# Optimization experiments

Hardware: AMD Instinct MI355X
Metric: run time of the kernel (lower is better)

Reference implementation:

```python
"""One inference step of a 2-layer hybrid autoregressive decoder trunk: interleaved token mixers
(layer 0: Mamba-2 SSD mixer, layer 1: causal multi-scale pooling mixer), each layer wrapped by a
macaron pair of half-step SwiGLU FFNs, pre-RMSNorm everywhere, one final RMSNorm. The same weights
serve a prompt group and a sample group.

Inputs:
  x_prompt   (BATCH, SEQ, D_MODEL)          new sequences, positions 0..SEQ-1
  x_sample   (DEC_BATCH, DEC_SEQ, D_MODEL)  new tokens at positions PAST_LEN..PAST_LEN+DEC_SEQ-1
  state_ssm  (N_SSD_LAYERS, DEC_BATCH, SSD_HEADS, SSD_HEAD_DIM, D_STATE)  SSD recurrent state
  state_conv (N_SSD_LAYERS, DEC_BATCH, CONV_W-1, CONV_DIM)  last pre-conv x/B/C rows
  state_pool (N_POOL_LAYERS, DEC_BATCH, MAX_WIN-1, D_POOL)  last pooled-input rows
  then the weights.
Returns the tuple
  (y_prompt (BATCH, SEQ, D_MODEL), y_sample (DEC_BATCH, DEC_SEQ, D_MODEL),
   new_ssm_prompt (N_SSD_LAYERS, BATCH, SSD_HEADS, SSD_HEAD_DIM, D_STATE),
   new_conv_prompt (N_SSD_LAYERS, BATCH, CONV_W-1, CONV_DIM),
   new_pool_prompt (N_POOL_LAYERS, BATCH, MAX_WIN-1, D_POOL),
   new_ssm_sample (N_SSD_LAYERS, DEC_BATCH, SSD_HEADS, SSD_HEAD_DIM, D_STATE),
   new_conv_sample (N_SSD_LAYERS, DEC_BATCH, CONV_W-1, CONV_DIM),
   new_pool_sample (N_POOL_LAYERS, DEC_BATCH, MAX_WIN-1, D_POOL)).
"""
import math
import jax, jax.numpy as jnp
from jax import lax

D_MODEL = 1024
BATCH = 8
SEQ = 2048
DEPTH = 2
DEC_BATCH = 128
DEC_SEQ = 8
PAST_LEN = 16384

D_INNER = 2 * D_MODEL
SSD_HEAD_DIM = 64
SSD_HEADS = D_INNER // SSD_HEAD_DIM
SSD_GROUPS = 8
SSD_HPG = SSD_HEADS // SSD_GROUPS
D_STATE = 128
CONV_W = 4
CONV_DIM = D_INNER + 2 * SSD_GROUPS * D_STATE
SSD_IN_DIM = D_INNER + CONV_DIM + SSD_HEADS
CHUNK = 128
POOL_WINDOWS = (2, 4, 8, 16)
N_POOL_GROUPS = len(POOL_WINDOWS)
D_POOL = D_MODEL
POOL_GROUP_DIM = D_POOL // N_POOL_GROUPS
MAX_WIN = max(POOL_WINDOWS)
D_FF = 2816
N_SSD_LAYERS = (DEPTH + 1) // 2
N_POOL_LAYERS = DEPTH // 2
EPS = 1e-6


def rmsnorm(x, g):
    xf = x.astype(jnp.float32)
    y = xf * lax.rsqrt(jnp.mean(xf * xf, axis=-1, keepdims=True) + EPS)
    return (y * g.astype(jnp.float32)).astype(x.dtype)


def swiglu(h, w_gate, w_up, w_down):
    return (jax.nn.silu(h @ w_gate) * (h @ w_up)) @ w_down


def causal_dwconv(u, buf, w, b):
    l = u.shape[1]
    ext = jnp.concatenate([buf.astype(u.dtype), u], axis=1)
    y = b
    for k in range(CONV_W):
        y = y + ext[:, k:k + l] * w[k]
    return y, ext[:, l:]


def ssd_scan(x, dt, A, Bm, Cm, h0):
    '''Chunked state-space-duality scan, exactly the per-token recurrence
    h_t = exp(dt_t A) h_{t-1} + dt_t x_t B_t^T,  y_t = C_t h_t.
    x (b,l,H,P) dt (b,l,H) A (H,) Bm/Cm (b,l,G,N) h0 (b,H,P,N). Returns y (b,l,H,P) f32, h_final.'''
    f32 = jnp.float32
    bsz, l = x.shape[:2]
    q = min(CHUNK, l)
    nc = -(-l // q)
    pad = nc * q - l
    if pad:
        padw = lambda a: jnp.pad(a, [(0, 0), (0, pad)] + [(0, 0)] * (a.ndim - 2))
        x, dt, Bm, Cm = padw(x), padw(dt), padw(Bm), padw(Cm)
    xc = x.reshape(bsz, nc, q, SSD_GROUPS, SSD_HPG, SSD_HEAD_DIM).astype(f32)
    dtc = dt.reshape(bsz, nc, q, SSD_GROUPS, SSD_HPG).astype(f32)
    Bc = Bm.reshape(bsz, nc, q, SSD_GROUPS, D_STATE).astype(f32)
    Cc = Cm.reshape(bsz, nc, q, SSD_GROUPS, D_STATE).astype(f32)
    a_cum = jnp.cumsum(dtc * A.reshape(SSD_GROUPS, SSD_HPG), axis=2)
    seg = a_cum[:, :, :, None] - a_cum[:, :, None]
    tril = jnp.tril(jnp.ones((q, q), dtype=bool))[:, :, None, None]
    decay = jnp.exp(jnp.where(tril, seg, -jnp.inf))
    xdt = xc * dtc[..., None]
    cb = jnp.einsum('bclgn,bcsgn->bclsg', Cc, Bc)
    y_diag = jnp.einsum('bclsgr,bcsgrp->bclgrp', cb[..., None] * decay, xdt)
    decay_end = jnp.exp(a_cum[:, :, -1:] - a_cum)
    chunk_states = jnp.einsum('bcsgn,bcsgr,bcsgrp->bcgrpn', Bc, decay_end, xdt)
    chunk_decay = jnp.exp(a_cum[:, :, -1])

    def step(h, inp):
        st, dec = inp
        return h * dec[..., None, None] + st, h

    h_init = h0.reshape(bsz, SSD_GROUPS, SSD_HPG, SSD_HEAD_DIM, D_STATE).astype(f32)
    h_final, h_starts = lax.scan(step, h_init,
                                 (jnp.moveaxis(chunk_states, 1, 0), jnp.moveaxis(chunk_decay, 1, 0)))
    h_starts = jnp.moveaxis(h_starts, 0, 1)
    y_off = jnp.einsum('bclgn,bclgr,bcgrpn->bclgrp', Cc, jnp.exp(a_cum), h_starts)
    y = (y_diag + y_off).reshape(bsz, nc * q, SSD_HEADS, SSD_HEAD_DIM)[:, :l]
    return y, h_final.reshape(bsz, SSD_HEADS, SSD_HEAD_DIM, D_STATE)


def ssd_mixer(h, ssm0, conv0, w_in, conv_w, conv_b, dt_bias, a_log, d_skip, norm_g, w_out):
    f32 = jnp.float32
    bsz, l, _ = h.shape
    proj = h @ w_in
    z, xbc, dt_raw = jnp.split(proj, [D_INNER, D_INNER + CONV_DIM], axis=-1)
    xbc, conv_new = causal_dwconv(xbc, conv0, conv_w, conv_b)
    xbc = jax.nn.silu(xbc)
    xs, Bm, Cm = jnp.split(xbc, [D_INNER, D_INNER + SSD_GROUPS * D_STATE], axis=-1)
    xs = xs.reshape(bsz, l, SSD_HEADS, SSD_HEAD_DIM)
    Bm = Bm.reshape(bsz, l, SSD_GROUPS, D_STATE)
    Cm = Cm.reshape(bsz, l, SSD_GROUPS, D_STATE)
    dt = jax.nn.softplus((dt_raw + dt_bias).astype(f32))
    A = -jnp.exp(a_log.astype(f32))
    y, ssm_new = ssd_scan(xs, dt, A, Bm, Cm, ssm0)
    y = y + d_skip.astype(f32)[:, None] * xs.astype(f32)
    y = y.reshape(bsz, l, D_INNER) * jax.nn.silu(z.astype(f32))
    yg = y.reshape(bsz, l, SSD_GROUPS, D_INNER // SSD_GROUPS)
    yg = yg * lax.rsqrt(jnp.mean(yg * yg, axis=-1, keepdims=True) + EPS)
    y = (yg.reshape(bsz, l, D_INNER) * norm_g.astype(f32)).astype(h.dtype)
    return y @ w_out, ssm_new.astype(ssm0.dtype), conv_new.astype(conv0.dtype)


def pool_mixer(h, buf, pos0, w_in, w_group, scale, w_out):
    '''Per channel group k: trailing mean over POOL_WINDOWS[k] positions (clipped at the sequence
    start, dividing by the number of valid rows) minus the token, then a per-group linear map,
    per-channel scale, output projection.'''
    f32 = jnp.float32
    bsz, l, _ = h.shape
    u = h @ w_in
    ext = jnp.concatenate([buf.astype(u.dtype), u], axis=1)
    cs = jnp.cumsum(ext.astype(f32), axis=1)
    cs = jnp.concatenate([jnp.zeros((bsz, 1, D_POOL), f32), cs], axis=1)
    end = cs[:, MAX_WIN:MAX_WIN + l]
    pos = (pos0 + jnp.arange(l)).astype(f32)
    outs = []
    for k, w in enumerate(POOL_WINDOWS):
        sl = slice(k * POOL_GROUP_DIM, (k + 1) * POOL_GROUP_DIM)
        count = jnp.minimum(jnp.float32(w), pos + 1.0)[None, :, None]
        mean = (end[..., sl] - cs[:, MAX_WIN - w:MAX_WIN - w + l, sl]) / count
        outs.append(mean - u[..., sl].astype(f32))
    mixed = jnp.stack(outs, axis=2).astype(u.dtype)
    mixed = jnp.einsum('blgc,gcd->blgd', mixed, w_group).reshape(bsz, l, D_POOL)
    return (mixed * scale) @ w_out, ext[:, l:].astype(buf.dtype)


def trunk(x, ssm_st, conv_st, pool_st, pos0,
          ffn_norm, ffn_w_gate, ffn_w_up, ffn_w_down, mix_norm,
          ssd_w_in, ssd_conv_w, ssd_conv_b, ssd_dt_bias, ssd_a_log, ssd_d, ssd_norm, ssd_w_out,
          pool_w_in, pool_w_group, pool_scale, pool_w_out, final_norm):
    new_ssm, new_conv, new_pool = [], [], []
    for i in range(DEPTH):
        x = x + 0.5 * swiglu(rmsnorm(x, ffn_norm[i, 0]), ffn_w_gate[i, 0], ffn_w_up[i, 0], ffn_w_down[i, 0])
        h = rmsnorm(x, mix_norm[i])
        j = i // 2
        if i % 2 == 0:
            m, s_new, c_new = ssd_mixer(h, ssm_st[j], conv_st[j], ssd_w_in[j], ssd_conv_w[j], ssd_conv_b[j],
                                        ssd_dt_bias[j], ssd_a_log[j], ssd_d[j], ssd_norm[j], ssd_w_out[j])
            new_ssm.append(s_new)
            new_conv.append(c_new)
        else:
            m, p_new = pool_mixer(h, pool_st[j], pos0, pool_w_in[j], pool_w_group[j], pool_scale[j], pool_w_out[j])
            new_pool.append(p_new)
        x = x + m
        x = x + 0.5 * swiglu(rmsnorm(x, ffn_norm[i, 1]), ffn_w_gate[i, 1], ffn_w_up[i, 1], ffn_w_down[i, 1])
    return rmsnorm(x, final_norm), jnp.stack(new_ssm), jnp.stack(new_conv), jnp.stack(new_pool)


def setup_inputs(seed: int = 0) -> dict:
    key = jax.random.key(seed)
    ks = jax.random.split(key, 24)
    f32 = jnp.float32

    def nrm(k, shape, scale):
        return jax.random.normal(k, shape, f32) * scale

    dt0 = jnp.exp(jax.random.uniform(ks[13], (N_SSD_LAYERS, SSD_HEADS), f32, math.log(1e-3), math.log(0.1)))
    return {
        'x_prompt': nrm(ks[0], (BATCH, SEQ, D_MODEL), 1.0),
        'x_sample': nrm(ks[1], (DEC_BATCH, DEC_SEQ, D_MODEL), 1.0),
        'state_ssm': nrm(ks[2], (N_SSD_LAYERS, DEC_BATCH, SSD_HEADS, SSD_HEAD_DIM, D_STATE), 0.1),
        'state_conv': nrm(ks[3], (N_SSD_LAYERS, DEC_BATCH, CONV_W - 1, CONV_DIM), 1.0),
        'state_pool': nrm(ks[4], (N_POOL_LAYERS, DEC_BATCH, MAX_WIN - 1, D_POOL), 1.0),
        'ffn_norm': 1.0 + nrm(ks[5], (DEPTH, 2, D_MODEL), 0.02),
        'ffn_w_gate': nrm(ks[6], (DEPTH, 2, D_MODEL, D_FF), D_MODEL ** -0.5),
        'ffn_w_up': nrm(ks[7], (DEPTH, 2, D_MODEL, D_FF), D_MODEL ** -0.5),
        'ffn_w_down': nrm(ks[8], (DEPTH, 2, D_FF, D_MODEL), D_FF ** -0.5),
        'mix_norm': 1.0 + nrm(ks[9], (DEPTH, D_MODEL), 0.02),
        'ssd_w_in': nrm(ks[10], (N_SSD_LAYERS, D_MODEL, SSD_IN_DIM), D_MODEL ** -0.5),
        'ssd_conv_w': nrm(ks[11], (N_SSD_LAYERS, CONV_W, CONV_DIM), CONV_W ** -0.5),
        'ssd_conv_b': nrm(ks[12], (N_SSD_LAYERS, CONV_DIM), 0.02),
        'ssd_dt_bias': dt0 + jnp.log(-jnp.expm1(-dt0)),
        'ssd_a_log': jnp.log(jax.random.uniform(ks[14], (N_SSD_LAYERS, SSD_HEADS), f32, 1.0, 16.0)),
        'ssd_d': 1.0 + nrm(ks[15], (N_SSD_LAYERS, SSD_HEADS), 0.1),
        'ssd_norm': 1.0 + nrm(ks[16], (N_SSD_LAYERS, D_INNER), 0.02),
        'ssd_w_out': nrm(ks[17], (N_SSD_LAYERS, D_INNER, D_MODEL), D_INNER ** -0.5),
        'pool_w_in': nrm(ks[18], (N_POOL_LAYERS, D_MODEL, D_POOL), D_MODEL ** -0.5),
        'pool_w_group': nrm(ks[19], (N_POOL_LAYERS, N_POOL_GROUPS, POOL_GROUP_DIM, POOL_GROUP_DIM), POOL_GROUP_DIM ** -0.5),
        'pool_scale': 1.0 + nrm(ks[20], (N_POOL_LAYERS, D_POOL), 0.1),
        'pool_w_out': nrm(ks[21], (N_POOL_LAYERS, D_POOL, D_MODEL), D_POOL ** -0.5),
        'final_norm': 1.0 + nrm(ks[22], (D_MODEL,), 0.02),
    }


def reference(x_prompt, x_sample, state_ssm, state_conv, state_pool,
              ffn_norm, ffn_w_gate, ffn_w_up, ffn_w_down, mix_norm,
              ssd_w_in, ssd_conv_w, ssd_conv_b, ssd_dt_bias, ssd_a_log, ssd_d, ssd_norm, ssd_w_out,
              pool_w_in, pool_w_group, pool_scale, pool_w_out, final_norm):
    bp = x_prompt.shape[0]
    ssm0 = jnp.zeros((N_SSD_LAYERS, bp, SSD_HEADS, SSD_HEAD_DIM, D_STATE), state_ssm.dtype)
    conv0 = jnp.zeros((N_SSD_LAYERS, bp, CONV_W - 1, CONV_DIM), state_conv.dtype)
    pool0 = jnp.zeros((N_POOL_LAYERS, bp, MAX_WIN - 1, D_POOL), state_pool.dtype)
    y_prompt, ssm_p, conv_p, pool_p = trunk(
        x_prompt, ssm0, conv0, pool0, 0,
        ffn_norm, ffn_w_gate, ffn_w_up, ffn_w_down, mix_norm,
        ssd_w_in, ssd_conv_w, ssd_conv_b, ssd_dt_bias, ssd_a_log, ssd_d, ssd_norm, ssd_w_out,
        pool_w_in, pool_w_group, pool_scale, pool_w_out, final_norm)
    y_sample, ssm_s, conv_s, pool_s = trunk(
        x_sample, state_ssm, state_conv, state_pool, PAST_LEN,
        ffn_norm, ffn_w_gate, ffn_w_up, ffn_w_down, mix_norm,
        ssd_w_in, ssd_conv_w, ssd_conv_b, ssd_dt_bias, ssd_a_log, ssd_d, ssd_norm, ssd_w_out,
        pool_w_in, pool_w_group, pool_scale, pool_w_out, final_norm)
    return (y_prompt, y_sample, ssm_p, conv_p, pool_p, ssm_s, conv_s, pool_s)
```

## Files before the change

kernel.hip:

```cpp
#include <hip/hip_runtime.h>
#include <hip/hip_cooperative_groups.h>
#include <cstdio>
namespace cg = cooperative_groups;

#define LAS __attribute__((address_space(3)))
typedef unsigned short bf16_t;
typedef short bf16x8 __attribute__((ext_vector_type(8)));
typedef float f32x4 __attribute__((ext_vector_type(4)));
typedef unsigned u32x4 __attribute__((ext_vector_type(4)));
typedef unsigned u32x2 __attribute__((ext_vector_type(2)));

constexpr int MP = 16384, MS = 1024, MT = MP + MS;
constexpr int DM = 1024, FF = 2816, DI = 2048, NPROJ = 6144, NINP = 6400, NIN = 6176;
constexpr float EPS = 1e-6f;
constexpr int NTHR = 512;
constexpr int LDS_BYTES = 131072;

constexpr size_t WS_WGU = 0;
constexpr size_t WS_WD = WS_WGU + (size_t)4 * 5632 * 1024 * 2;
constexpr size_t WS_WIN = WS_WD + (size_t)4 * 1024 * 2816 * 2;
constexpr size_t WS_WOUT = WS_WIN + (size_t)NINP * 1024 * 2;
constexpr size_t WS_WPIN = WS_WOUT + (size_t)1024 * 2048 * 2;
constexpr size_t WS_WPG = WS_WPIN + (size_t)1024 * 1024 * 2;
constexpr size_t WS_WPOUT = WS_WPG + (size_t)1024 * 256 * 2;
constexpr size_t WS_XRES = WS_WPOUT + (size_t)1024 * 1024 * 2;
constexpr size_t WS_XB = WS_XRES + (size_t)MT * 1024 * 4;
constexpr size_t WS_SSQ = WS_XB + (size_t)MT * 1024 * 2;
constexpr size_t WS_YSS = WS_SSQ + (size_t)MT * 16 * 4;
constexpr size_t WS_DT = WS_YSS + (size_t)MT * 64 * 4;
constexpr size_t WS_YG = WS_DT + (size_t)MT * 32 * 4;
constexpr size_t WS_R1 = WS_YG + (size_t)MT * 2048 * 2;
constexpr size_t WS_END = WS_R1 + (size_t)MT * NPROJ * 2;

constexpr size_t O_Y = 0;
constexpr size_t O_SSMP = (size_t)MT * 1024;
constexpr size_t O_CONVP = O_SSMP + (size_t)8 * 32 * 64 * 128;
constexpr size_t O_POOLP = O_CONVP + (size_t)8 * 3 * 4096;
constexpr size_t O_SSMS = O_POOLP + (size_t)8 * 15 * 1024;
constexpr size_t O_CONVS = O_SSMS + (size_t)128 * 32 * 64 * 128;
constexpr size_t O_POOLS = O_CONVS + (size_t)128 * 3 * 4096;

struct Args { const float* in[23]; float* out; unsigned char* ws; };
typedef const __attribute__((address_space(4))) Args* KArgs;
__device__ __forceinline__ KArgs kargs() { KArgs p = (KArgs)__builtin_amdgcn_kernarg_segment_ptr(); asm volatile("" : "+s"(p)); return p; }

__device__ __forceinline__ unsigned f2bf(float f) { unsigned u = __float_as_uint(f); u += 0x7FFFu + ((u >> 16) & 1u); return u >> 16; }
__device__ __forceinline__ unsigned pk2(float lo, float hi) { return f2bf(lo) | (f2bf(hi) << 16); }
__device__ __forceinline__ unsigned cvt_pk_bf16(float lo, float hi) { unsigned r; asm volatile("v_cvt_pk_bf16_f32 %0, %1, %2" : "=v"(r) : "v"(lo), "v"(hi)); return r; }
__device__ __forceinline__ float bflo(unsigned w) { return __uint_as_float(w << 16); }
__device__ __forceinline__ float bfhi(unsigned w) { return __uint_as_float(w & 0xffff0000u); }
__device__ __forceinline__ float bf1(bf16_t v) { return __uint_as_float(((unsigned)v) << 16); }
__device__ __forceinline__ float silu_f(float v) { return v / (1.0f + __expf(-v)); }
__device__ __forceinline__ float wave_sum(float v) {
#pragma unroll
    for (int o = 1; o < 64; o <<= 1) v += __shfl_xor(v, o);
    return v;
}
#define LDS_WAIT() asm volatile("s_waitcnt lgkmcnt(0)" ::: "memory")

constexpr int BM = 256, BK = 64, HALF = 128, HTB = HALF * BK * 2, NXCD = 8, WGM = 8;
__device__ __forceinline__ int lds_byte(int r, int c) { const int st = (r >> 4) * 2 + (c >> 5), rr = r & 15, cc = c & 31, ob = rr * 64 + cc * 2; return st * 1024 + (ob ^ (((ob >> 9) & 1) << 5)); }
__device__ __forceinline__ void stage_rc(int b, int& R, int& C) { const int st = b / 1024, sb = b % 1024, swz = sb ^ (((sb >> 9) & 1) << 5); R = (st >> 1) * 16 + swz / 64; C = (st & 1) * 32 + (swz % 64) / 2; }
__device__ __forceinline__ int perm32(int rho) { const int n = rho >> 4, i = rho & 15; return 8 * (i >> 2) + 4 * n + (i & 3); }

struct Unit { int pm, pn; };
struct Order {
    int nM, nN, nwg, G, c;
    __device__ __forceinline__ void init(int nM_, int nN_, int G_, int c_) { nM = nM_; nN = nN_; nwg = nM * nN; G = G_; c = c_; }
    __device__ __forceinline__ bool next(int i, Unit& u) const {
        const long L = (long)i * G + c; if (L >= nwg) return false;
        int wgid = (int)L; { const int q = nwg / NXCD, r = nwg % NXCD, xcd = wgid % NXCD, off = wgid / NXCD; wgid = (xcd < r ? xcd * (q + 1) : r * (q + 1) + (xcd - r) * q) + off; }
        const int nig = WGM * nN, gid = wgid / nig, fm = gid * WGM, gsz = (nM - fm) < WGM ? (nM - fm) : WGM;
        u.pm = fm + ((wgid % nig) % gsz); u.pn = (wgid % nig) / gsz; return true;
    }
};

template <class Epi>
__device__ __forceinline__ void gemm_phase(LAS unsigned char* lds, const bf16_t* A, int lda, int a_pn_off, const bf16_t* Bt, int K, const Order& S, const Epi& E) {
    int tid_ = threadIdx.x; asm volatile("" : "+v"(tid_));
    const int tid = tid_, wid = __builtin_amdgcn_readfirstlane(tid >> 6), lane = tid & 63, wr = wid >> 2, wc = wid & 3, fr = lane & 15, fq = lane >> 4;
    const int nt = K / BK;
    unsigned voffA[2], voffB[2];
#pragma unroll
    for (int i = 0; i < 2; ++i) { int R, C; stage_rc(tid * 16 + i * 8192, R, C); const int Rb = Epi::PERM ? ((R & ~31) + perm32(R & 31)) : R;
        voffA[i] = (unsigned)(R * lda + C) * 2u; voffB[i] = (unsigned)(Rb * K + C) * 2u; }
    const size_t kstep = (size_t)(BK * 2);
    const size_t hstepA = (size_t)HALF * lda * 2, hstepB = (size_t)HALF * K * 2;
    const size_t tstepA = 2 * hstepA, tstepB = 2 * hstepB;
    const unsigned ldsw = (unsigned)wid * 1024u;
    const int aoff = lds_byte(wr * 64 + fr, fq * 8), boff = lds_byte(wc * 32 + fr, fq * 8);
#define PG8_SA(b, h) (((b) * 2 + (h)) * HTB)
#define PG8_SB(b, h) ((4 + (b) * 2 + (h)) * HTB)
#define PG8_STAGE(bufoff, gbase, voff) do { _Pragma("unroll") for (int _i = 0; _i < 2; ++_i) \
        __builtin_amdgcn_global_load_lds((const unsigned*)((const char*)(gbase) + (voff)[_i]), (LAS unsigned*)(lds + (bufoff) + ldsw + _i * 8192), 16, 0, 0); } while (0)
#define PG8_LDA(dst, b, h) do { _Pragma("unroll") for (int m = 0; m < 4; ++m) _Pragma("unroll") for (int k = 0; k < 2; ++k) dst[m][k] = *(const LAS bf16x8*)(lds + PG8_SA(b, h) + aoff + m * 2048 + k * 1024); } while (0)
#define PG8_LDB(dst, b, h) do { _Pragma("unroll") for (int n = 0; n < 2; ++n) _Pragma("unroll") for (int k = 0; k < 2; ++k) dst[n][k] = *(const LAS bf16x8*)(lds + PG8_SB(b, h) + boff + n * 2048 + k * 1024); } while (0)
#define PG8_MMA(ai, bj, At, Bt_) do { __builtin_amdgcn_s_setprio(1); _Pragma("unroll") for (int m = 0; m < 4; ++m) _Pragma("unroll") for (int n = 0; n < 2; ++n) _Pragma("unroll") for (int k = 0; k < 2; ++k) \
        acc[ai][bj][m][n] = __builtin_amdgcn_mfma_f32_16x16x32_bf16(Bt_[n][k], At[m][k], acc[ai][bj][m][n], 0, 0, 0); __builtin_amdgcn_s_setprio(0); } while (0)
#define PG8_WAIT_V(n) asm volatile("s_waitcnt vmcnt(" #n ")" ::: "memory")
#define PG8_WAIT_L(n) asm volatile("s_waitcnt lgkmcnt(" #n ")" ::: "memory")
#define PG8_BAR __builtin_amdgcn_s_barrier()
#define PG8_SCHED __builtin_amdgcn_sched_barrier(0)
    Unit cur, nxt; int ui = 0;
    if (!S.next(0, cur)) return;
    f32x4 acc[2][2][4][2];
#pragma unroll
    for (int a = 0; a < 2; ++a)
#pragma unroll
        for (int b = 0; b < 2; ++b)
#pragma unroll
            for (int m = 0; m < 4; ++m)
#pragma unroll
                for (int n = 0; n < 2; ++n) acc[a][b][m][n] = (f32x4){0.f, 0.f, 0.f, 0.f};
    bf16x8 At[4][2], B0[2][2], B1[2][2];
    const char* cA = (const char*)A + (size_t)cur.pm * tstepA + (size_t)cur.pn * a_pn_off * 2; const char* cB = (const char*)Bt + (size_t)cur.pn * tstepB;
    PG8_STAGE(PG8_SB(0, 0), cB, voffB); PG8_STAGE(PG8_SA(0, 0), cA, voffA); PG8_STAGE(PG8_SB(0, 1), cB + hstepB, voffB); PG8_STAGE(PG8_SA(0, 1), cA + hstepA, voffA);
    if (wr == 1) PG8_BAR;
    PG8_WAIT_V(4); PG8_BAR;
    PG8_STAGE(PG8_SB(1, 0), cB + kstep, voffB); PG8_STAGE(PG8_SA(1, 0), cA + kstep, voffA); PG8_STAGE(PG8_SB(1, 1), cB + hstepB + kstep, voffB);
    PG8_WAIT_V(6); PG8_BAR;
    for (;;) {
        const bool has_next = S.next(ui + 1, nxt);
        const char* nA = has_next ? (const char*)A + (size_t)nxt.pm * tstepA + (size_t)nxt.pn * a_pn_off * 2 : cA; const char* nB = has_next ? (const char*)Bt + (size_t)nxt.pn * tstepB : cB;
        for (int t = 0; t < nt; t += 2) {
            const bool last = (t == nt - 2);
            const char* a1 = cA + (size_t)(t + 1) * kstep;
            const char* a2 = last ? nA : cA + (size_t)(t + 2) * kstep; const char* b2 = last ? nB : cB + (size_t)(t + 2) * kstep;
            const char* a3 = a2 + kstep; const char* b3 = b2 + kstep;
            PG8_LDB(B0, 0, 0); PG8_SCHED; PG8_LDA(At, 0, 0); PG8_STAGE(PG8_SA(1, 1), a1 + hstepA, voffA);
            PG8_WAIT_L(8); PG8_BAR; PG8_WAIT_L(0); PG8_MMA(0, 0, At, B0); PG8_BAR; PG8_SCHED;
            PG8_LDB(B1, 0, 1); PG8_STAGE(PG8_SB(0, 0), b2, voffB);
            PG8_BAR; PG8_WAIT_L(0); PG8_MMA(0, 1, At, B1); PG8_BAR;
            PG8_LDA(At, 0, 1); PG8_STAGE(PG8_SA(0, 0), a2, voffA);
            PG8_BAR; PG8_WAIT_L(0); PG8_MMA(1, 0, At, B0); PG8_BAR; PG8_SCHED;
            PG8_STAGE(PG8_SB(0, 1), b2 + hstepB, voffB);
            PG8_WAIT_V(6); PG8_BAR; PG8_MMA(1, 1, At, B1); PG8_BAR;
            PG8_LDB(B0, 1, 0); PG8_SCHED; PG8_LDA(At, 1, 0); PG8_STAGE(PG8_SA(0, 1), a2 + hstepA, voffA);
            PG8_WAIT_L(8); PG8_BAR; PG8_WAIT_L(0); PG8_MMA(0, 0, At, B0); PG8_BAR; PG8_SCHED;
            PG8_LDB(B1, 1, 1); PG8_STAGE(PG8_SB(1, 0), b3, voffB);
            PG8_BAR; PG8_WAIT_L(0); PG8_MMA(0, 1, At, B1); PG8_BAR;
            PG8_LDA(At, 1, 1); PG8_STAGE(PG8_SA(1, 0), a3, voffA);
            PG8_BAR; PG8_WAIT_L(0); PG8_MMA(1, 0, At, B0); PG8_BAR; PG8_SCHED;
            PG8_STAGE(PG8_SB(1, 1), b3 + hstepB, voffB);
            PG8_WAIT_V(6); PG8_BAR; PG8_MMA(1, 1, At, B1); PG8_BAR;
        }
        E(acc, cur, wr, wc, fr, fq);
        if (!has_next) break;
#pragma unroll
        for (int a = 0; a < 2; ++a)
#pragma unroll
            for (int b = 0; b < 2; ++b)
#pragma unroll
                for (int m = 0; m < 4; ++m)
#pragma unroll
                    for (int n = 0; n < 2; ++n) acc[a][b][m][n] = (f32x4){0.f, 0.f, 0.f, 0.f};
        cur = nxt; cA = nA; cB = nB; ++ui;
    }
    PG8_WAIT_V(0);
    if (wr == 0) PG8_BAR;
    PG8_BAR;
#undef PG8_SA
#undef PG8_SB
#undef PG8_STAGE
#undef PG8_LDA
#undef PG8_LDB
#undef PG8_MMA
#undef PG8_WAIT_V
#undef PG8_WAIT_L
#undef PG8_BAR
#undef PG8_SCHED
}

__device__ __forceinline__ float row_rstd(const float* ssq, int r, int fq) {
    const f32x4 q = *(const f32x4*)(ssq + (size_t)r * 16 + fq * 4);
    float s = (q[0] + q[1]) + (q[2] + q[3]);
    s += __shfl_xor(s, 16); s += __shfl_xor(s, 32);
    return rsqrtf(s * (1.0f / 1024.0f) + EPS);
}

struct EpiSwiGLU {
    static constexpr bool PERM = true;
    bf16_t* act; const float* ssq;
    __device__ __forceinline__ void operator()(const f32x4 (&acc)[2][2][4][2], const Unit& u, int wr, int wc, int fr, int fq) const {
        const int row0 = u.pm * BM + wr * 64 + fr, col0 = u.pn * 128 + wc * 32 + 8 * fq;
#pragma unroll
        for (int ai = 0; ai < 2; ++ai)
#pragma unroll
            for (int m = 0; m < 4; ++m) {
                const int r = row0 + ai * HALF + m * 16;
                const float rs = row_rstd(ssq, r, fq);
                float o[8];
#pragma unroll
                for (int n = 0; n < 2; ++n)
#pragma unroll
                    for (int j = 0; j < 4; ++j) { const float g = acc[ai][0][m][n][j] * rs, uu = acc[ai][1][m][n][j] * rs; o[n * 4 + j] = silu_f(g) * uu; }
                u32x4 w; w.x = cvt_pk_bf16(o[0], o[1]); w.y = cvt_pk_bf16(o[2], o[3]); w.z = cvt_pk_bf16(o[4], o[5]); w.w = cvt_pk_bf16(o[6], o[7]);
                *(u32x4*)(act + (size_t)r * FF + col0) = w;
            }
    }
};

struct EpiResid {
    static constexpr bool PERM = false;
    const float* rin0; const float* rin1; float* rout; bf16_t* xb; float* ssq; float scale;
    __device__ __forceinline__ void operator()(const f32x4 (&acc)[2][2][4][2], const Unit& u, int wr, int wc, int fr, int fq) const {
        const float* rin = (u.pm < 64) ? rin0 : rin1;
        const int row0 = u.pm * BM + wr * 64 + fr, col0 = u.pn * BM + wc * 32 + 4 * fq;
#pragma unroll
        for (int ai = 0; ai < 2; ++ai)
#pragma unroll
            for (int m = 0; m < 4; ++m) {
                const int r = row0 + ai * HALF + m * 16; const size_t off = (size_t)r * DM + col0; float ss = 0.f;
#pragma unroll
                for (int bj = 0; bj < 2; ++bj)
#pragma unroll
                    for (int n = 0; n < 2; ++n) {
                        const size_t c = off + bj * HALF + n * 16;
                        const f32x4 b = *(const f32x4*)(rin + c);
                        const f32x4 o = b + acc[ai][bj][m][n] * scale;
                        *(f32x4*)(rout + c) = o;
                        u32x2 w; w.x = cvt_pk_bf16(o[0], o[1]); w.y = cvt_pk_bf16(o[2], o[3]);
                        *(u32x2*)(xb + c) = w;
                        ss += (o[0] * o[0] + o[1] * o[1]) + (o[2] * o[2] + o[3] * o[3]);
                    }
                ss += __shfl_xor(ss, 16); ss += __shfl_xor(ss, 32);
                if (fq == 0) ssq[(size_t)r * 16 + u.pn * 4 + wc] = ss;
            }
    }
};

struct EpiProj {
    static constexpr bool PERM = true;
    bf16_t* proj; float* dtraw; const float* ssq; float* convp; float* convs;
    __device__ __forceinline__ void operator()(const f32x4 (&acc)[2][2][4][2], const Unit& u, int wr, int wc, int fr, int fq) const {
        const int row0 = u.pm * BM + wr * 64 + fr, cb = u.pn * BM + wc * 32 + 8 * fq;
#pragma unroll
        for (int ai = 0; ai < 2; ++ai)
#pragma unroll
            for (int m = 0; m < 4; ++m) {
                const int r = row0 + ai * HALF + m * 16;
                const float rs = row_rstd(ssq, r, fq);
                float* cdst = nullptr;
                if (r < MP) { const int t = r & 2047; if (t >= 2045) cdst = convp + ((size_t)(r >> 11) * 3 + (t - 2045)) * 4096; }
                else { const int q = r - MP, t = q & 7; if (t >= 5) cdst = convs + ((size_t)(q >> 3) * 3 + (t - 5)) * 4096; }
#pragma unroll
                for (int bj = 0; bj < 2; ++bj) {
                    const int c0 = cb + bj * HALF;
                    const f32x4 v0 = acc[ai][bj][m][0] * rs, v1 = acc[ai][bj][m][1] * rs;
                    if (c0 < NPROJ) {
                        u32x4 w; w.x = cvt_pk_bf16(v0[0], v0[1]); w.y = cvt_pk_bf16(v0[2], v0[3]); w.z = cvt_pk_bf16(v1[0], v1[1]); w.w = cvt_pk_bf16(v1[2], v1[3]);
                        *(u32x4*)(proj + (size_t)r * NPROJ + c0) = w;
                        if (c0 >= 2048 && cdst) { *(f32x4*)(cdst + (c0 - 2048)) = v0; *(f32x4*)(cdst + (c0 - 2048) + 4) = v1; }
                    } else if (c0 < NIN) {
                        float* d = dtraw + (size_t)r * 32 + (c0 - NPROJ);
                        *(f32x4*)d = v0; *(f32x4*)(d + 4) = v1;
                    }
                }
            }
    }
};

struct EpiPoolIn {
    static constexpr bool PERM = true;
    bf16_t* ub; const float* ssq; float* poolp; float* pools;
    __device__ __forceinline__ void operator()(const f32x4 (&acc)[2][2][4][2], const Unit& u, int wr, int wc, int fr, int fq) const {
        const int row0 = u.pm * BM + wr * 64 + fr, cb = u.pn * BM + wc * 32 + 8 * fq;
#pragma unroll
        for (int ai = 0; ai < 2; ++ai)
#pragma unroll
            for (int m = 0; m < 4; ++m) {
                const int r = row0 + ai * HALF + m * 16;
                const float rs = row_rstd(ssq, r, fq);
                float* pdst = nullptr;
                if (r < MP) { const int t = r & 2047; if (t >= 2033) pdst = poolp + ((size_t)(r >> 11) * 15 + (t - 2033)) * 1024; }
                else { const int q = r - MP, t = q & 7; pdst = pools + ((size_t)(q >> 3) * 15 + 7 + t) * 1024; }
#pragma unroll
                for (int bj = 0; bj < 2; ++bj) {
                    const int c0 = cb + bj * HALF;
                    const f32x4 v0 = acc[ai][bj][m][0] * rs, v1 = acc[ai][bj][m][1] * rs;
                    u32x4 w; w.x = cvt_pk_bf16(v0[0], v0[1]); w.y = cvt_pk_bf16(v0[2], v0[3]); w.z = cvt_pk_bf16(v1[0], v1[1]); w.w = cvt_pk_bf16(v1[2], v1[3]);
                    *(u32x4*)(ub + (size_t)r * DM + c0) = w;
                    if (pdst) { *(f32x4*)(pdst + c0) = v0; *(f32x4*)(pdst + c0 + 4) = v1; }
                }
            }
    }
};

struct EpiBf16 {
    static constexpr bool PERM = true;
    bf16_t* O; int ldc;
    __device__ __forceinline__ void operator()(const f32x4 (&acc)[2][2][4][2], const Unit& u, int wr, int wc, int fr, int fq) const {
        const int row0 = u.pm * BM + wr * 64 + fr, cb = u.pn * BM + wc * 32 + 8 * fq;
#pragma unroll
        for (int ai = 0; ai < 2; ++ai)
#pragma unroll
            for (int m = 0; m < 4; ++m) {
                const int r = row0 + ai * HALF + m * 16;
#pragma unroll
                for (int bj = 0; bj < 2; ++bj) {
                    const f32x4 v0 = acc[ai][bj][m][0], v1 = acc[ai][bj][m][1];
                    u32x4 w; w.x = cvt_pk_bf16(v0[0], v0[1]); w.y = cvt_pk_bf16(v0[2], v0[3]); w.z = cvt_pk_bf16(v1[0], v1[1]); w.w = cvt_pk_bf16(v1[2], v1[3]);
                    *(u32x4*)(O + (size_t)r * ldc + cb + bj * HALF) = w;
                }
            }
    }
};

__device__ __forceinline__ void transpose_item(const float* W, int ldw, const float* kscale, bf16_t* WT, int K, int k0, int n0, int drow0, LAS float* scr, int lane) {
#pragma unroll 8
    for (int i = 0; i < 32; ++i) { const int kk = 2 * i + (lane >> 5); float v = W[(size_t)(k0 + kk) * ldw + n0 + (lane & 31)]; if (kscale) v *= kscale[k0 + kk]; scr[kk * 33 + (lane & 31)] = v; }
    LDS_WAIT(); asm volatile("" ::: "memory");
    const int c = lane & 7;
#pragma unroll
    for (int j = 0; j < 4; ++j) { const int n = (lane >> 3) + 8 * j; const LAS float* s = scr + (8 * c) * 33 + n;
        u32x4 o; o.x = pk2(s[0 * 33], s[1 * 33]); o.y = pk2(s[2 * 33], s[3 * 33]); o.z = pk2(s[4 * 33], s[5 * 33]); o.w = pk2(s[6 * 33], s[7 * 33]);
        *(u32x4*)(WT + (size_t)(drow0 + n) * K + k0 + 8 * c) = o; }
    LDS_WAIT(); asm volatile("" ::: "memory");
}

__device__ __forceinline__ void phase_prep(LAS unsigned char* lds, int G, int bid) {
    const KArgs ap = kargs();
#define a (*ap)
    int tid_ = threadIdx.x; asm volatile("" : "+v"(tid_));
    const int tid = tid_, lane = tid & 63, wave = tid >> 6;
    LAS float* scr = (LAS float*)(lds + wave * 8448);
    const int gw = bid * 8 + wave, NGW = G * 8;
    unsigned char* ws = a.ws;
    constexpr int I_FF = 1408, N_FF = 12 * I_FF, I_IN = 16 * 193, I_OUT = 32 * 32, I_PIN = 512, I_PG = 128, I_POUT = 512;
    constexpr int NITEMS = N_FF + I_IN + I_OUT + I_PIN + I_PG + I_POUT;
    for (int it = gw; it < NITEMS; it += NGW) {
        int r = it;
        if (r < N_FF) {
            const int mat = r / I_FF, rr = r % I_FF, type = mat >> 2, f = mat & 3;
            if (type < 2) {
                const int kb = rr / 88, nb = rr % 88, n0 = nb * 32;
                const float* W = (type == 0 ? a.in[6] : a.in[7]) + (size_t)f * 1024 * 2816;
                transpose_item(W, 2816, a.in[5] + f * 1024, (bf16_t*)(ws + WS_WGU) + (size_t)f * 5632 * 1024, 1024, kb * 64, n0, (n0 >> 7) * 256 + (n0 & 127) + type * 128, scr, lane);
            } else {
                const int kb = rr / 32, nb = rr % 32;
                transpose_item(a.in[8] + (size_t)f * 2816 * 1024, 1024, nullptr, (bf16_t*)(ws + WS_WD) + (size_t)f * 1024 * 2816, 2816, kb * 64, nb * 32, nb * 32, scr, lane);
            }
            continue;
        }
        r -= N_FF;
        if (r < I_IN) { const int kb = r / 193, nb = r % 193; transpose_item(a.in[10], NIN, a.in[9], (bf16_t*)(ws + WS_WIN), 1024, kb * 64, nb * 32, nb * 32, scr, lane); continue; }
        r -= I_IN;
        if (r < I_OUT) { const int kb = r / 32, nb = r % 32; transpose_item(a.in[17], 1024, a.in[16], (bf16_t*)(ws + WS_WOUT), 2048, kb * 64, nb * 32, nb * 32, scr, lane); continue; }
        r -= I_OUT;
        if (r < I_PIN) { const int kb = r / 32, nb = r % 32; transpose_item(a.in[18], 1024, a.in[9] + 1024, (bf16_t*)(ws + WS_WPIN), 1024, kb * 64, nb * 32, nb * 32, scr, lane); continue; }
        r -= I_PIN;
        if (r < I_PG) { const int g = r >> 5, rr = r & 31, kb = rr >> 3, nb = rr & 7; transpose_item(a.in[19] + (size_t)g * 65536, 256, nullptr, (bf16_t*)(ws + WS_WPG), 256, kb * 64, nb * 32, g * 256 + nb * 32, scr, lane); continue; }
        r -= I_PG;
        { const int kb = r / 32, nb = r % 32; transpose_item(a.in[21], 1024, a.in[20], (bf16_t*)(ws + WS_WPOUT), 1024, kb * 64, nb * 32, nb * 32, scr, lane); }
    }
    {
        u32x4* z = (u32x4*)((bf16_t*)(ws + WS_WIN) + (size_t)NIN * 1024);
        const int nz = (NINP - NIN) * 1024 / 8;
        for (int i = bid * NTHR + tid; i < nz; i += G * NTHR) z[i] = (u32x4){0u, 0u, 0u, 0u};
    }
    bf16_t* xb = (bf16_t*)(ws + WS_XB); float* ssq = (float*)(ws + WS_SSQ);
    for (int row = gw; row < MT; row += NGW) {
        const float* xr = (row < MP) ? a.in[0] + (size_t)row * DM : a.in[1] + (size_t)(row - MP) * DM;
        float s = 0.f;
#pragma unroll
        for (int j = 0; j < 4; ++j) {
            const f32x4 v = *(const f32x4*)(xr + 4 * lane + 256 * j);
            s += (v[0] * v[0] + v[1] * v[1]) + (v[2] * v[2] + v[3] * v[3]);
            u32x2 w; w.x = cvt_pk_bf16(v[0], v[1]); w.y = cvt_pk_bf16(v[2], v[3]);
            *(u32x2*)(xb + (size_t)row * DM + 4 * lane + 256 * j) = w;
        }
        s = wave_sum(s);
        if (lane < 16) ssq[(size_t)row * 16 + lane] = (lane == 0) ? s : 0.f;
    }
#undef a
}

constexpr int SX = 72, SW = 136;
constexpr int L_XT = 0;
constexpr int L_BS = L_XT + 64 * SX * 2;
constexpr int L_CS = L_BS + 64 * SW * 2;
constexpr int L_BWT = L_CS + 64 * SW * 2;
constexpr int L_LS = L_BWT + 128 * SX * 2;
constexpr int L_HB = L_LS + 64 * SX * 2;
constexpr int L_ZS = L_HB + 64 * SW * 2;
constexpr int L_DT = L_ZS + 64 * SX * 2;
constexpr int L_AC = L_DT + 256;
constexpr int L_SCAN_END = L_AC + 256;
static_assert(L_SCAN_END <= LDS_BYTES, "scan LDS");

__device__ __forceinline__ f32x4 mfma16(bf16x8 a, bf16x8 b, f32x4 c) { return __builtin_amdgcn_mfma_f32_16x16x32_bf16(a, b, c, 0, 0, 0); }

__device__ __forceinline__ void unpack8(const u32x4 w, float (&o)[8]) {
    o[0] = bflo(w.x); o[1] = bfhi(w.x); o[2] = bflo(w.y); o[3] = bfhi(w.y); o[4] = bflo(w.z); o[5] = bfhi(w.z); o[6] = bflo(w.w); o[7] = bfhi(w.w);
}

__device__ __forceinline__ void scan_prompt_item(LAS unsigned char* lds, int b, int h) {
    const KArgs ap = kargs();
#define a (*ap)
    int tid_ = threadIdx.x; asm volatile("" : "+v"(tid_));
    const int tid = tid_, lane = tid & 63, w = __builtin_amdgcn_readfirstlane(tid >> 6), fr = lane & 15, fq = lane >> 4;
    const int g = h >> 2;
    unsigned char* ws = a.ws;
    const bf16_t* proj = (const bf16_t*)(ws + WS_R1);
    const float* dtraw = (const float*)(ws + WS_DT);
    bf16_t* yg = (bf16_t*)(ws + WS_YG); float* yss = (float*)(ws + WS_YSS);
    const int r0 = b * 2048;
    const float dtb = a.in[13][h], Ah = -__expf(a.in[14][h]), Dh = a.in[15][h];
    LAS bf16_t* XT = (LAS bf16_t*)(lds + L_XT); LAS bf16_t* BS = (LAS bf16_t*)(lds + L_BS); LAS bf16_t* CS = (LAS bf16_t*)(lds + L_CS);
    LAS bf16_t* BWT = (LAS bf16_t*)(lds + L_BWT); LAS bf16_t* LS = (LAS bf16_t*)(lds + L_LS); LAS bf16_t* HB = (LAS bf16_t*)(lds + L_HB);
    LAS bf16_t* ZS = (LAS bf16_t*)(lds + L_ZS); LAS float* DTS = (LAS float*)(lds + L_DT); LAS float* ACS = (LAS float*)(lds + L_AC);
    const int cgi = tid % 40, seg = tid / 40, s0 = seg * 6;
    const bool conv_on = (s0 < 64);
    const int colbase = (cgi < 8) ? (2048 + h * 64 + cgi * 8) : (cgi < 24) ? (4096 + g * 128 + (cgi - 8) * 8) : (5120 + g * 128 + (cgi - 24) * 8);
    float cw[4][8], cbias[8];
    {
        const float* cwp = a.in[11] + (colbase - 2048); const float* cbp = a.in[12] + (colbase - 2048);
#pragma unroll
        for (int k = 0; k < 4; ++k)
#pragma unroll
            for (int e = 0; e < 8; ++e) cw[k][e] = cwp[k * 4096 + e];
#pragma unroll
        for (int e = 0; e < 8; ++e) cbias[e] = cbp[e];
    }
    for (int i = tid; i < 64 * SW / 2; i += NTHR) ((LAS unsigned*)HB)[i] = 0u;
    f32x4 hacc[4];
#pragma unroll
    for (int q = 0; q < 4; ++q) hacc[q] = (f32x4){0.f, 0.f, 0.f, 0.f};

#pragma unroll 1
    for (int c = 0; c < 32; ++c) {
        const int t0 = c * 64;
        float dtl, acl, wgt;
        {
            const float v = dtraw[(size_t)(r0 + t0 + lane) * 32 + h] + dtb;
            dtl = (v > 20.f) ? v : log1pf(__expf(v));
            float s = dtl * Ah;
#pragma unroll
            for (int o = 1; o < 64; o <<= 1) { const float n = __shfl_up(s, o); if (lane >= o) s += n; }
            acl = s;
            const float tot = __shfl(s, 63);
            wgt = dtl * __expf(tot - acl);
            if (w == 0) { DTS[lane] = dtl; ACS[lane] = acl; }
        }
        {
            const int s = tid >> 3, q = tid & 7;
            const u32x4 zv = *(const u32x4*)(proj + (size_t)(r0 + t0 + s) * NPROJ + h * 64 + q * 8);
            *(LAS u32x4*)(ZS + s * SX + q * 8) = zv;
        }
        float wsh[6];
#pragma unroll
        for (int e = 0; e < 6; ++e) { const int si = s0 + e; wsh[e] = __shfl(wgt, si < 64 ? si : 63); }
        if (conv_on) {
            u32x4 rows[9];
#pragma unroll
            for (int i = 0; i < 9; ++i) {
                const int t = t0 + s0 - 3 + i;
                const int tc = t < 0 ? 0 : (t > 2047 ? 2047 : t);
                u32x4 v = *(const u32x4*)(proj + (size_t)(r0 + tc) * NPROJ + colbase);
                if (t < 0) v = (u32x4){0u, 0u, 0u, 0u};
                rows[i] = v;
            }
            float p0[8], p1[8], p2[8];
            unpack8(rows[0], p0); unpack8(rows[1], p1); unpack8(rows[2], p2);
#pragma unroll
            for (int e = 0; e < 6; ++e) {
                const int s = s0 + e;
                float cur[8]; unpack8(rows[3 + e], cur);
                if (s < 64) {
                    float y[8];
#pragma unroll
                    for (int k = 0; k < 8; ++k) { const float v = cbias[k] + cw[0][k] * p0[k] + cw[1][k] * p1[k] + cw[2][k] * p2[k] + cw[3][k] * cur[k]; y[k] = silu_f(v); }
                    if (cgi < 8) {
#pragma unroll
                        for (int k = 0; k < 8; ++k) XT[(cgi * 8 + k) * SX + s] = (bf16_t)f2bf(y[k]);
                    } else if (cgi < 24) {
                        const int n0 = (cgi - 8) * 8;
                        u32x4 pk; pk.x = pk2(y[0], y[1]); pk.y = pk2(y[2], y[3]); pk.z = pk2(y[4], y[5]); pk.w = pk2(y[6], y[7]);
                        *(LAS u32x4*)(BS + s * SW + n0) = pk;
                        const float ws_ = wsh[e];
#pragma unroll
                        for (int k = 0; k < 8; ++k) BWT[(n0 + k) * SX + s] = (bf16_t)f2bf(y[k] * ws_);
                    } else {
                        const int n0 = (cgi - 24) * 8;
                        u32x4 pk; pk.x = pk2(y[0], y[1]); pk.y = pk2(y[2], y[3]); pk.z = pk2(y[4], y[5]); pk.w = pk2(y[6], y[7]);
                        *(LAS u32x4*)(CS + s * SW + n0) = pk;
                    }
                }
#pragma unroll
                for (int k = 0; k < 8; ++k) { p0[k] = p1[k]; p1[k] = p2[k]; p2[k] = cur[k]; }
            }
        }
        __syncthreads();
        {
            const int lt = w >> 1;
#pragma unroll
            for (int q = 0; q < 2; ++q) {
                const int st = (w & 1) * 2 + q;
                f32x4 acc = (f32x4){0.f, 0.f, 0.f, 0.f};
                if (st <= lt) {
#pragma unroll
                    for (int kk = 0; kk < 4; ++kk) {
                        const bf16x8 av = *(const LAS bf16x8*)(CS + (lt * 16 + fr) * SW + kk * 32 + fq * 8);
                        const bf16x8 bv = *(const LAS bf16x8*)(BS + (st * 16 + fr) * SW + kk * 32 + fq * 8);
                        acc = mfma16(av, bv, acc);
                    }
                }
                const int s = st * 16 + fr; const float acs = ACS[s], dts = DTS[s];
#pragma unroll
                for (int j = 0; j < 4; ++j) {
                    const int l = lt * 16 + fq * 4 + j;
                    const float v = (s <= l) ? acc[j] * __expf(ACS[l] - acs) * dts : 0.f;
                    LS[l * SX + s] = (bf16_t)f2bf(v);
                }
            }
        }
        __syncthreads();
        {
            const int lt = w >> 1; float ssr[4] = {0.f, 0.f, 0.f, 0.f};
#pragma unroll
            for (int q = 0; q < 2; ++q) {
                const int pt = (w & 1) * 2 + q;
                f32x4 a1 = (f32x4){0.f, 0.f, 0.f, 0.f}, a2 = (f32x4){0.f, 0.f, 0.f, 0.f};
#pragma unroll
                for (int kk = 0; kk < 2; ++kk) {
                    const bf16x8 av = *(const LAS bf16x8*)(LS + (lt * 16 + fr) * SX + kk * 32 + fq * 8);
                    const bf16x8 bv = *(const LAS bf16x8*)(XT + (pt * 16 + fr) * SX + kk * 32 + fq * 8);
                    a1 = mfma16(av, bv, a1);
                }
#pragma unroll
                for (int kk = 0; kk < 4; ++kk) {
                    const bf16x8 av = *(const LAS bf16x8*)(CS + (lt * 16 + fr) * SW + kk * 32 + fq * 8);
                    const bf16x8 bv = *(const LAS bf16x8*)(HB + (pt * 16 + fr) * SW + kk * 32 + fq * 8);
                    a2 = mfma16(av, bv, a2);
                }
                const int p = pt * 16 + fr, l0 = lt * 16 + fq * 4;
                const u32x2 xw = *(const LAS u32x2*)(XT + p * SX + l0);
                const float xv[4] = {bflo(xw.x), bfhi(xw.x), bflo(xw.y), bfhi(xw.y)};
#pragma unroll
                for (int j = 0; j < 4; ++j) {
                    const int l = l0 + j;
                    const float y = a1[j] + __expf(ACS[l]) * a2[j] + Dh * xv[j];
                    const float z = bf1(ZS[l * SX + p]);
                    const float yv = y * silu_f(z);
                    yg[(size_t)(r0 + t0 + l) * DI + h * 64 + p] = (bf16_t)f2bf(yv);
                    ssr[j] += yv * yv;
                }
            }
#pragma unroll
            for (int j = 0; j < 4; ++j) {
                float s = ssr[j];
                s += __shfl_xor(s, 1); s += __shfl_xor(s, 2); s += __shfl_xor(s, 4); s += __shfl_xor(s, 8);
                if (fr == 0) yss[(size_t)(r0 + t0 + lt * 16 + fq * 4 + j) * 64 + h * 2 + (w & 1)] = s;
            }
        }
        {
            const int pt = w >> 1; const float dec = __expf(ACS[63]);
#pragma unroll
            for (int q = 0; q < 4; ++q) {
                const int nt = (w & 1) * 4 + q;
                hacc[q] = hacc[q] * dec;
#pragma unroll
                for (int kk = 0; kk < 2; ++kk) {
                    const bf16x8 av = *(const LAS bf16x8*)(XT + (pt * 16 + fr) * SX + kk * 32 + fq * 8);
                    const bf16x8 bv = *(const LAS bf16x8*)(BWT + (nt * 16 + fr) * SX + kk * 32 + fq * 8);
                    hacc[q] = mfma16(av, bv, hacc[q]);
                }
            }
        }
        __syncthreads();
        {
            const int pt = w >> 1;
#pragma unroll
            for (int q = 0; q < 4; ++q) {
                const int n = ((w & 1) * 4 + q) * 16 + fr;
#pragma unroll
                for (int j = 0; j < 4; ++j) HB[(pt * 16 + fq * 4 + j) * SW + n] = (bf16_t)f2bf(hacc[q][j]);
            }
        }
    }
    {
        float* so = a.out + O_SSMP + (size_t)(b * 32 + h) * 64 * 128;
        const int pt = w >> 1;
#pragma unroll
        for (int q = 0; q < 4; ++q) {
            const int n = ((w & 1) * 4 + q) * 16 + fr;
#pragma unroll
            for (int j = 0; j < 4; ++j) so[(size_t)(pt * 16 + fq * 4 + j) * 128 + n] = hacc[q][j];
        }
    }
#undef a
}

constexpr int LS_X = 0, LS_B = LS_X + 8 * 64 * 4, LS_C = LS_B + 8 * 128 * 4, LS_DT = LS_C + 8 * 128 * 4, LS_Y = LS_DT + 64, LS_END = LS_Y + 8 * 64 * 4;
__device__ __forceinline__ void scan_sample_item(LAS unsigned char* lds, int b, int h) {
    const KArgs ap = kargs();
#define a (*ap)
    int tid_ = threadIdx.x; asm volatile("" : "+v"(tid_));
    const int tid = tid_, lane = tid & 63, w = tid >> 6;
    const int g = h >> 2;
    unsigned char* ws = a.ws;
    const bf16_t* proj = (const bf16_t*)(ws + WS_R1);
    const float* dtraw = (const float*)(ws + WS_DT);
    bf16_t* yg = (bf16_t*)(ws + WS_YG); float* yss = (float*)(ws + WS_YSS);
    const int r0 = MP + b * 8;
    const float Ah = -__expf(a.in[14][h]), Dh = a.in[15][h];
    LAS float* XS = (LAS float*)(lds + LS_X); LAS float* BSs = (LAS float*)(lds + LS_B); LAS float* CSs = (LAS float*)(lds + LS_C);
    LAS float* DTs = (LAS float*)(lds + LS_DT); LAS float* YS = (LAS float*)(lds + LS_Y);
    const int p = tid >> 3, nb = (tid & 7) * 16;
    const float* hin = a.in[2] + ((size_t)(b * 32 + h) * 64 + p) * 128 + nb;
    f32x4 hs[4];
#pragma unroll
    for (int i = 0; i < 4; ++i) hs[i] = *(const f32x4*)(hin + 4 * i);
    if (tid < 320) {
        const int col = (tid < 64) ? (2048 + h * 64 + tid) : (tid < 192) ? (4096 + g * 128 + (tid - 64)) : (5120 + g * 128 + (tid - 192));
        const int ch = col - 2048;
        const float w0 = a.in[11][ch], w1 = a.in[11][4096 + ch], w2 = a.in[11][8192 + ch], w3 = a.in[11][12288 + ch], bb = a.in[12][ch];
        const float* cs = a.in[3] + (size_t)b * 3 * 4096 + ch;
        float q0 = cs[0], q1 = cs[4096], q2 = cs[8192];
        LAS float* dst = (tid < 64) ? (XS + tid) : (tid < 192) ? (BSs + (tid - 64)) : (CSs + (tid - 192));
        const int dstride = (tid < 64) ? 64 : 128;
#pragma unroll
        for (int t = 0; t < 8; ++t) {
            const float cur = bf1(proj[(size_t)(r0 + t) * NPROJ + col]);
            const float v = bb + w0 * q0 + w1 * q1 + w2 * q2 + w3 * cur;
            dst[t * dstride] = silu_f(v);
            q0 = q1; q1 = q2; q2 = cur;
        }
    } else if (tid < 328) {
        const int t = tid - 320;
        const float v = dtraw[(size_t)(r0 + t) * 32 + h] + a.in[13][h];
        DTs[t] = (v > 20.f) ? v : log1pf(__expf(v));
    }
    __syncthreads();
#pragma unroll
    for (int t = 0; t < 8; ++t) {
        const float dt = DTs[t], dec = __expf(dt * Ah), xv = XS[t * 64 + p] * dt;
        float yp = 0.f;
#pragma unroll
        for (int i = 0; i < 4; ++i) {
            const f32x4 bv = *(const LAS f32x4*)(BSs + t * 128 + nb + 4 * i);
            const f32x4 cv = *(const LAS f32x4*)(CSs + t * 128 + nb + 4 * i);
            hs[i] = hs[i] * dec + bv * xv;
            yp += (hs[i][0] * cv[0] + hs[i][1] * cv[1]) + (hs[i][2] * cv[2] + hs[i][3] * cv[3]);
        }
        yp += __shfl_xor(yp, 1); yp += __shfl_xor(yp, 2); yp += __shfl_xor(yp, 4);
        if ((tid & 7) == 0) YS[t * 64 + p] = yp;
    }
    {
        float* so = a.out + O_SSMS + ((size_t)(b * 32 + h) * 64 + p) * 128 + nb;
#pragma unroll
        for (int i = 0; i < 4; ++i) *(f32x4*)(so + 4 * i) = hs[i];
    }
    __syncthreads();
    {
        const int t = w;
        const float y = YS[t * 64 + lane] + Dh * XS[t * 64 + lane];
        const float z = bf1(proj[(size_t)(r0 + t) * NPROJ + h * 64 + lane]);
        const float yv = y * silu_f(z);
        yg[(size_t)(r0 + t) * DI + h * 64 + lane] = (bf16_t)f2bf(yv);
        const float s = wave_sum(yv * yv);
        if (lane < 2) yss[(size_t)(r0 + t) * 64 + h * 2 + lane] = (lane == 0) ? s : 0.f;
    }
#undef a
}

__device__ __forceinline__ void phase_scan(LAS unsigned char* lds, int G, int bid) {
    for (int it = bid; it < 256; it += G) { __syncthreads(); scan_prompt_item(lds, it >> 5, it & 31); }
    for (int it = bid; it < 4096; it += G) { __syncthreads(); scan_sample_item(lds, it >> 5, it & 31); }
}

__device__ __forceinline__ void phase_ynorm(int G, int bid) {
    const KArgs ap = kargs();
#define a (*ap)
    bf16_t* yg = (bf16_t*)(a.ws + WS_YG); const float* yss = (const float*)(a.ws + WS_YSS);
    const int total = MT * 256;
    int tid_ = threadIdx.x; asm volatile("" : "+v"(tid_));
    for (int idx = bid * NTHR + tid_; idx < total; idx += G * NTHR) {
        const int r = idx >> 8, cc = idx & 255, g = cc >> 5;
        const f32x4 s0 = *(const f32x4*)(yss + (size_t)r * 64 + g * 8), s1 = *(const f32x4*)(yss + (size_t)r * 64 + g * 8 + 4);
        const float ss = ((s0[0] + s0[1]) + (s0[2] + s0[3])) + ((s1[0] + s1[1]) + (s1[2] + s1[3]));
        const float rs = rsqrtf(ss * (1.0f / 256.0f) + EPS);
        u32x4* ptr = (u32x4*)(yg + (size_t)r * DI + cc * 8);
        const u32x4 v = *ptr; float f[8]; unpack8(v, f);
        u32x4 o; o.x = cvt_pk_bf16(f[0] * rs, f[1] * rs); o.y = cvt_pk_bf16(f[2] * rs, f[3] * rs); o.z = cvt_pk_bf16(f[4] * rs, f[5] * rs); o.w = cvt_pk_bf16(f[6] * rs, f[7] * rs);
        *ptr = o;
    }
#undef a
}

__device__ __forceinline__ void phase_poolstats(int G, int bid) {
    const KArgs ap = kargs();
#define a (*ap)
    const bf16_t* ub = (const bf16_t*)(a.ws + WS_R1);
    bf16_t* mixed = (bf16_t*)(a.ws + WS_R1 + (size_t)MT * DM * 2);
    const float* spool = a.in[4];
    const int total = MT * 128;
    int tid_ = threadIdx.x; asm volatile("" : "+v"(tid_));
    for (int idx = bid * NTHR + tid_; idx < total; idx += G * NTHR) {
        const int r = idx >> 7, cc = idx & 127, c0 = cc * 8, k = cc >> 5, wlen = 2 << k;
        float sum[8] = {0.f, 0.f, 0.f, 0.f, 0.f, 0.f, 0.f, 0.f}; float own[8]; float cnt;
        {
            const u32x4 v = *(const u32x4*)(ub + (size_t)r * DM + c0); unpack8(v, own);
        }
        if (r < MP) {
            const int t = r & 2047; const int n = (t + 1 < wlen) ? (t + 1) : wlen; cnt = (float)n;
            for (int i = 0; i < n; ++i) { const u32x4 v = *(const u32x4*)(ub + (size_t)(r - i) * DM + c0); float f[8]; unpack8(v, f);
#pragma unroll
                for (int e = 0; e < 8; ++e) sum[e] += f[e]; }
        } else {
            const int q = r - MP, bb = q >> 3, t = q & 7; cnt = (float)wlen;
            for (int i = 0; i < wlen; ++i) {
                const int e_ = 15 + t - i;
                if (e_ >= 15) { const u32x4 v = *(const u32x4*)(ub + (size_t)(MP + bb * 8 + (e_ - 15)) * DM + c0); float f[8]; unpack8(v, f);
#pragma unroll
                    for (int e = 0; e < 8; ++e) sum[e] += f[e]; }
                else { const float* sp = spool + ((size_t)bb * 15 + e_) * 1024 + c0; const f32x4 v0 = *(const f32x4*)sp, v1 = *(const f32x4*)(sp + 4);
#pragma unroll
                    for (int e = 0; e < 4; ++e) { sum[e] += v0[e]; sum[4 + e] += v1[e]; } }
            }
        }
        const float inv = 1.0f / cnt;
        u32x4 o; o.x = cvt_pk_bf16(sum[0] * inv - own[0], sum[1] * inv - own[1]); o.y = cvt_pk_bf16(sum[2] * inv - own[2], sum[3] * inv - own[3]);
        o.z = cvt_pk_bf16(sum[4] * inv - own[4], sum[5] * inv - own[5]); o.w = cvt_pk_bf16(sum[6] * inv - own[6], sum[7] * inv - own[7]);
        *(u32x4*)(mixed + (size_t)r * DM + c0) = o;
    }
    float* pools = a.out + O_POOLS;
    const int tot2 = 128 * 7 * 256;
    for (int idx = bid * NTHR + tid_; idx < tot2; idx += G * NTHR) {
        const int c4 = idx & 255, j = (idx >> 8) % 7, bb = idx / (7 * 256);
        *(f32x4*)(pools + ((size_t)bb * 15 + j) * 1024 + c4 * 4) = *(const f32x4*)(spool + ((size_t)bb * 15 + 8 + j) * 1024 + c4 * 4);
    }
#undef a
}

__device__ __forceinline__ void phase_final(int G, int bid) {
    const KArgs ap = kargs();
#define a (*ap)
    const float* xres = (const float*)(a.ws + WS_XRES); const float* ssq = (const float*)(a.ws + WS_SSQ); const float* gn = a.in[22];
    float* y = a.out + O_Y;
    const int total = MT * 256;
    int tid_ = threadIdx.x; asm volatile("" : "+v"(tid_));
    for (int idx = bid * NTHR + tid_; idx < total; idx += G * NTHR) {
        const int r = idx >> 8, c4 = idx & 255;
        const float* sp = ssq + (size_t)r * 16;
        const f32x4 q0 = *(const f32x4*)sp, q1 = *(const f32x4*)(sp + 4), q2 = *(const f32x4*)(sp + 8), q3 = *(const f32x4*)(sp + 12);
        const float ss = (((q0[0] + q0[1]) + (q0[2] + q0[3])) + ((q1[0] + q1[1]) + (q1[2] + q1[3]))) + (((q2[0] + q2[1]) + (q2[2] + q2[3])) + ((q3[0] + q3[1]) + (q3[2] + q3[3])));
        const float rs = rsqrtf(ss * (1.0f / 1024.0f) + EPS);
        const f32x4 v = *(const f32x4*)(xres + (size_t)r * DM + c4 * 4), gg = *(const f32x4*)(gn + c4 * 4);
        *(f32x4*)(y + (size_t)r * DM + c4 * 4) = v * rs * gg;
    }
#undef a
}

__device__ __forceinline__ void run_ffn_up(LAS unsigned char* lds, int f, int G, int bid) {
    const KArgs ap = kargs(); unsigned char* ws = ap->ws;
    EpiSwiGLU e; e.act = (bf16_t*)(ws + WS_R1); e.ssq = (const float*)(ws + WS_SSQ);
    Order S; S.init(MT / BM, 5632 / BM, G, bid);
    gemm_phase(lds, (const bf16_t*)(ws + WS_XB), DM, 0, (const bf16_t*)(ws + WS_WGU) + (size_t)f * 5632 * 1024, DM, S, e);
}
__device__ __forceinline__ void run_resid(LAS unsigned char* lds, int which, int f, int G, int bid) {
    const KArgs ap = kargs(); unsigned char* ws = ap->ws;
    float* xres = (float*)(ws + WS_XRES);
    EpiResid e; e.rin0 = xres; e.rin1 = xres; e.rout = xres; e.xb = (bf16_t*)(ws + WS_XB); e.ssq = (float*)(ws + WS_SSQ); e.scale = (which == 0) ? 0.5f : 1.0f;
    if (which == 0 && f == 0) { e.rin0 = ap->in[0]; e.rin1 = ap->in[1] - (size_t)MP * DM; }
    const bf16_t* A; const bf16_t* Bt; int K;
    if (which == 0) { A = (const bf16_t*)(ws + WS_R1); Bt = (const bf16_t*)(ws + WS_WD) + (size_t)f * 1024 * 2816; K = FF; }
    else if (which == 1) { A = (const bf16_t*)(ws + WS_YG); Bt = (const bf16_t*)(ws + WS_WOUT); K = DI; }
    else { A = (const bf16_t*)(ws + WS_R1) + (size_t)2 * MT * DM; Bt = (const bf16_t*)(ws + WS_WPOUT); K = DM; }
    Order S; S.init(MT / BM, DM / BM, G, bid);
    gemm_phase(lds, A, K, 0, Bt, K, S, e);
}
__device__ __forceinline__ void run_proj(LAS unsigned char* lds, int G, int bid) {
    const KArgs ap = kargs(); unsigned char* ws = ap->ws;
    EpiProj e; e.proj = (bf16_t*)(ws + WS_R1); e.dtraw = (float*)(ws + WS_DT); e.ssq = (const float*)(ws + WS_SSQ); e.convp = ap->out + O_CONVP; e.convs = ap->out + O_CONVS;
    Order S; S.init(MT / BM, NINP / BM, G, bid);
    gemm_phase(lds, (const bf16_t*)(ws + WS_XB), DM, 0, (const bf16_t*)(ws + WS_WIN), DM, S, e);
}
__device__ __forceinline__ void run_poolin(LAS unsigned char* lds, int G, int bid) {
    const KArgs ap = kargs(); unsigned char* ws = ap->ws;
    EpiPoolIn e; e.ub = (bf16_t*)(ws + WS_R1); e.ssq = (const float*)(ws + WS_SSQ); e.poolp = ap->out + O_POOLP; e.pools = ap->out + O_POOLS;
    Order S; S.init(MT / BM, DM / BM, G, bid);
    gemm_phase(lds, (const bf16_t*)(ws + WS_XB), DM, 0, (const bf16_t*)(ws + WS_WPIN), DM, S, e);
}
__device__ __forceinline__ void run_poolgrp(LAS unsigned char* lds, int G, int bid) {
    const KArgs ap = kargs(); unsigned char* ws = ap->ws;
    bf16_t* ub = (bf16_t*)(ws + WS_R1);
    EpiBf16 e; e.O = ub + (size_t)2 * MT * DM; e.ldc = DM;
    Order S; S.init(MT / BM, DM / BM, G, bid);
    gemm_phase(lds, ub + (size_t)MT * DM, DM, 256, (const bf16_t*)(ws + WS_WPG), 256, S, e);
}

__global__ void __launch_bounds__(NTHR, 2) fwd_megakernel(Args a_unused) {
    extern __shared__ __attribute__((aligned(16))) unsigned char lds_raw[];
    LAS unsigned char* lds = (LAS unsigned char*)lds_raw;
    cg::grid_group grid = cg::this_grid();
    const int G = gridDim.x, bid = blockIdx.x;

    phase_prep(lds, G, bid);
    grid.sync();
#pragma unroll 1
    for (int f = 0; f < 4; ++f) {
        run_ffn_up(lds, f, G, bid);
        grid.sync();
        run_resid(lds, 0, f, G, bid);
        grid.sync();
        if (f == 0) {
            run_proj(lds, G, bid);
            grid.sync();
            phase_scan(lds, G, bid);
            grid.sync();
            phase_ynorm(G, bid);
            grid.sync();
            run_resid(lds, 1, f, G, bid);
            grid.sync();
        }
        if (f == 2) {
            run_poolin(lds, G, bid);
            grid.sync();
            phase_poolstats(G, bid);
            grid.sync();
            run_poolgrp(lds, G, bid);
            grid.sync();
            run_resid(lds, 2, f, G, bid);
            grid.sync();
        }
    }
    phase_final(G, bid);
}

extern "C" void kernel_launch(void* const* d_in, const int* in_sizes, int n_in, void* d_out, int out_size, void* d_ws, size_t ws_size, hipStream_t stream) {
    static int grid_blocks = 0;
    if (grid_blocks == 0) {
        if (n_in != 23 || ws_size < WS_END) { fprintf(stderr, "kernel_launch: need 23 inputs and %zu B of workspace (got %d, %zu)\n", (size_t)WS_END, n_in, ws_size); grid_blocks = -1; return; }
        int dev = 0, cus = 0, per_cu = 0;
        (void)hipGetDevice(&dev);
        (void)hipDeviceGetAttribute(&cus, hipDeviceAttributeMultiprocessorCount, dev);
        if (hipFuncSetAttribute((const void*)fwd_megakernel, hipFuncAttributeMaxDynamicSharedMemorySize, LDS_BYTES) != hipSuccess) { fprintf(stderr, "kernel_launch: hipFuncSetAttribute failed\n"); }
        if (hipOccupancyMaxActiveBlocksPerMultiprocessor(&per_cu, (const void*)fwd_megakernel, NTHR, LDS_BYTES) != hipSuccess || per_cu < 1) { fprintf(stderr, "kernel_launch: occupancy query gave %d\n", per_cu); per_cu = 1; }
        (void)hipGetLastError();
        if (per_cu > 1) per_cu = 1;
        grid_blocks = cus * per_cu;
    }
    if (grid_blocks < 0) return;
    Args a{};
    for (int i = 0; i < 23; ++i) a.in[i] = (const float*)d_in[i];
    a.out = (float*)d_out; a.ws = (unsigned char*)d_ws;
    void* args[] = {&a};
    hipError_t e = hipLaunchCooperativeKernel((const void*)fwd_megakernel, dim3(grid_blocks), dim3(NTHR), args, LDS_BYTES, stream);
    if (e != hipSuccess) fprintf(stderr, "cooperative launch failed: %s (grid %d)\n", hipGetErrorString(e), grid_blocks);
}
```

Before: 3.536 ms.

## Split prompt conv into its own phase and prefetch scan inputs across iterations

```diff
diff --git a/kernel.hip b/kernel.hip
--- a/kernel.hip
+++ b/kernel.hip
@@ -30,7 +30,8 @@
 constexpr size_t WS_DT = WS_YSS + (size_t)MT * 64 * 4;
 constexpr size_t WS_YG = WS_DT + (size_t)MT * 32 * 4;
 constexpr size_t WS_R1 = WS_YG + (size_t)MT * 2048 * 2;
-constexpr size_t WS_END = WS_R1 + (size_t)MT * NPROJ * 2;
+constexpr size_t WS_HALO = WS_R1 + (size_t)MT * NPROJ * 2;
+constexpr size_t WS_END = WS_HALO + (size_t)8 * 32 * 3 * 4096 * 2;
 
 constexpr size_t O_Y = 0;
 constexpr size_t O_SSMP = (size_t)MT * 1024;
@@ -50,7 +51,7 @@
 __device__ __forceinline__ float bflo(unsigned w) { return __uint_as_float(w << 16); }
 __device__ __forceinline__ float bfhi(unsigned w) { return __uint_as_float(w & 0xffff0000u); }
 __device__ __forceinline__ float bf1(bf16_t v) { return __uint_as_float(((unsigned)v) << 16); }
-__device__ __forceinline__ float silu_f(float v) { return v / (1.0f + __expf(-v)); }
+__device__ __forceinline__ float silu_f(float v) { return v * __builtin_amdgcn_rcpf(1.0f + __expf(-v)); }
 __device__ __forceinline__ float wave_sum(float v) {
 #pragma unroll
     for (int o = 1; o < 64; o <<= 1) v += __shfl_xor(v, o);
@@ -178,17 +179,26 @@
     return rsqrtf(s * (1.0f / 1024.0f) + EPS);
 }
 
+__device__ __forceinline__ void row_rstd8(const float* ssq, int row0, int fq, float (&rs)[8]) {
+    f32x4 q[8];
+#pragma unroll
+    for (int i = 0; i < 8; ++i) q[i] = *(const f32x4*)(ssq + (size_t)(row0 + (i >> 2) * HALF + (i & 3) * 16) * 16 + fq * 4);
+#pragma unroll
+    for (int i = 0; i < 8; ++i) { float s = (q[i][0] + q[i][1]) + (q[i][2] + q[i][3]); s += __shfl_xor(s, 16); s += __shfl_xor(s, 32); rs[i] = rsqrtf(s * (1.0f / 1024.0f) + EPS); }
+}
+
 struct EpiSwiGLU {
     static constexpr bool PERM = true;
     bf16_t* act; const float* ssq;
     __device__ __forceinline__ void operator()(const f32x4 (&acc)[2][2][4][2], const Unit& u, int wr, int wc, int fr, int fq) const {
         const int row0 = u.pm * BM + wr * 64 + fr, col0 = u.pn * 128 + wc * 32 + 8 * fq;
+        float rs8[8]; row_rstd8(ssq, row0, fq, rs8);
 #pragma unroll
         for (int ai = 0; ai < 2; ++ai)
 #pragma unroll
             for (int m = 0; m < 4; ++m) {
                 const int r = row0 + ai * HALF + m * 16;
-                const float rs = row_rstd(ssq, r, fq);
+                const float rs = rs8[ai * 4 + m];
                 float o[8];
 #pragma unroll
                 for (int n = 0; n < 2; ++n)
@@ -207,7 +217,14 @@
         const float* rin = (u.pm < 64) ? rin0 : rin1;
         const int row0 = u.pm * BM + wr * 64 + fr, col0 = u.pn * BM + wc * 32 + 4 * fq;
 #pragma unroll
-        for (int ai = 0; ai < 2; ++ai)
+        for (int ai = 0; ai < 2; ++ai) {
+            f32x4 rb[4][2][2];
+#pragma unroll
+            for (int m = 0; m < 4; ++m)
+#pragma unroll
+                for (int bj = 0; bj < 2; ++bj)
+#pragma unroll
+                    for (int n = 0; n < 2; ++n) rb[m][bj][n] = *(const f32x4*)(rin + (size_t)(row0 + ai * HALF + m * 16) * DM + col0 + bj * HALF + n * 16);
 #pragma unroll
             for (int m = 0; m < 4; ++m) {
                 const int r = row0 + ai * HALF + m * 16; const size_t off = (size_t)r * DM + col0; float ss = 0.f;
@@ -216,7 +233,7 @@
 #pragma unroll
                     for (int n = 0; n < 2; ++n) {
                         const size_t c = off + bj * HALF + n * 16;
-                        const f32x4 b = *(const f32x4*)(rin + c);
+                        const f32x4 b = rb[m][bj][n];
                         const f32x4 o = b + acc[ai][bj][m][n] * scale;
                         *(f32x4*)(rout + c) = o;
                         u32x2 w; w.x = cvt_pk_bf16(o[0], o[1]); w.y = cvt_pk_bf16(o[2], o[3]);
@@ -226,22 +243,25 @@
                 ss += __shfl_xor(ss, 16); ss += __shfl_xor(ss, 32);
                 if (fq == 0) ssq[(size_t)r * 16 + u.pn * 4 + wc] = ss;
             }
+        }
     }
 };
 
 struct EpiProj {
     static constexpr bool PERM = true;
-    bf16_t* proj; float* dtraw; const float* ssq; float* convp; float* convs;
+    bf16_t* proj; float* dtraw; const float* ssq; float* convp; float* convs; bf16_t* halo;
     __device__ __forceinline__ void operator()(const f32x4 (&acc)[2][2][4][2], const Unit& u, int wr, int wc, int fr, int fq) const {
         const int row0 = u.pm * BM + wr * 64 + fr, cb = u.pn * BM + wc * 32 + 8 * fq;
+        float rs8[8]; row_rstd8(ssq, row0, fq, rs8);
 #pragma unroll
         for (int ai = 0; ai < 2; ++ai)
 #pragma unroll
             for (int m = 0; m < 4; ++m) {
                 const int r = row0 + ai * HALF + m * 16;
-                const float rs = row_rstd(ssq, r, fq);
-                float* cdst = nullptr;
-                if (r < MP) { const int t = r & 2047; if (t >= 2045) cdst = convp + ((size_t)(r >> 11) * 3 + (t - 2045)) * 4096; }
+                const float rs = rs8[ai * 4 + m];
+                float* cdst = nullptr; bf16_t* hdst = nullptr;
+                if (r < MP) { const int t = r & 2047; if (t >= 2045) cdst = convp + ((size_t)(r >> 11) * 3 + (t - 2045)) * 4096;
+                    else if ((t & 63) >= 61) hdst = halo + (((size_t)(r >> 11) * 32 + (t >> 6) + 1) * 3 + ((t & 63) - 61)) * 4096; }
                 else { const int q = r - MP, t = q & 7; if (t >= 5) cdst = convs + ((size_t)(q >> 3) * 3 + (t - 5)) * 4096; }
 #pragma unroll
                 for (int bj = 0; bj < 2; ++bj) {
@@ -251,6 +271,7 @@
                         u32x4 w; w.x = cvt_pk_bf16(v0[0], v0[1]); w.y = cvt_pk_bf16(v0[2], v0[3]); w.z = cvt_pk_bf16(v1[0], v1[1]); w.w = cvt_pk_bf16(v1[2], v1[3]);
                         *(u32x4*)(proj + (size_t)r * NPROJ + c0) = w;
                         if (c0 >= 2048 && cdst) { *(f32x4*)(cdst + (c0 - 2048)) = v0; *(f32x4*)(cdst + (c0 - 2048) + 4) = v1; }
+                        if (c0 >= 2048 && hdst) *(u32x4*)(hdst + (c0 - 2048)) = w;
                     } else if (c0 < NIN) {
                         float* d = dtraw + (size_t)r * 32 + (c0 - NPROJ);
                         *(f32x4*)d = v0; *(f32x4*)(d + 4) = v1;
@@ -265,12 +286,13 @@
     bf16_t* ub; const float* ssq; float* poolp; float* pools;
     __device__ __forceinline__ void operator()(const f32x4 (&acc)[2][2][4][2], const Unit& u, int wr, int wc, int fr, int fq) const {
         const int row0 = u.pm * BM + wr * 64 + fr, cb = u.pn * BM + wc * 32 + 8 * fq;
+        float rs8[8]; row_rstd8(ssq, row0, fq, rs8);
 #pragma unroll
         for (int ai = 0; ai < 2; ++ai)
 #pragma unroll
             for (int m = 0; m < 4; ++m) {
                 const int r = row0 + ai * HALF + m * 16;
-                const float rs = row_rstd(ssq, r, fq);
+                const float rs = rs8[ai * 4 + m];
                 float* pdst = nullptr;
                 if (r < MP) { const int t = r & 2047; if (t >= 2033) pdst = poolp + ((size_t)(r >> 11) * 15 + (t - 2033)) * 1024; }
                 else { const int q = r - MP, t = q & 7; pdst = pools + ((size_t)(q >> 3) * 15 + 7 + t) * 1024; }
@@ -394,6 +416,53 @@
     o[0] = bflo(w.x); o[1] = bfhi(w.x); o[2] = bflo(w.y); o[3] = bfhi(w.y); o[4] = bflo(w.z); o[5] = bfhi(w.z); o[6] = bflo(w.w); o[7] = bfhi(w.w);
 }
 
+__device__ __forceinline__ void lds_barrier() { asm volatile("s_waitcnt lgkmcnt(0)" ::: "memory"); __builtin_amdgcn_s_barrier(); asm volatile("" ::: "memory"); }
+
+__device__ __forceinline__ void phase_conv(int G, int bid) {
+    const KArgs ap = kargs();
+    int tid_ = threadIdx.x; asm volatile("" : "+v"(tid_));
+    const int tid = tid_, cgl = tid & 127, seg = tid >> 7;
+    unsigned char* ws = ap->ws;
+    bf16_t* proj = (bf16_t*)(ws + WS_R1); const bf16_t* halo = (const bf16_t*)(ws + WS_HALO);
+    const float* cwg = ap->in[11]; const float* cbg = ap->in[12];
+#pragma unroll 1
+    for (int item = bid; item < 1024; item += G) {
+        const int tile = item >> 2, slab = item & 3, b = tile >> 5, ti = tile & 31;
+        const int ch0 = slab * 1024 + cgl * 8;
+        const size_t rowt = (size_t)b * 2048 + ti * 64;
+        float cw[4][8], cbias[8];
+#pragma unroll
+        for (int k = 0; k < 4; ++k) { const f32x4 w0 = *(const f32x4*)(cwg + k * 4096 + ch0), w1 = *(const f32x4*)(cwg + k * 4096 + ch0 + 4);
+#pragma unroll
+            for (int e = 0; e < 4; ++e) { cw[k][e] = w0[e]; cw[k][4 + e] = w1[e]; } }
+        { const f32x4 b0 = *(const f32x4*)(cbg + ch0), b1 = *(const f32x4*)(cbg + ch0 + 4);
+#pragma unroll
+            for (int e = 0; e < 4; ++e) { cbias[e] = b0[e]; cbias[4 + e] = b1[e]; } }
+        u32x4 rows[19];
+#pragma unroll
+        for (int i = 0; i < 19; ++i) {
+            const int trel = seg * 16 - 3 + i;
+            if (trel >= 0) rows[i] = *(const u32x4*)(proj + (rowt + trel) * NPROJ + 2048 + ch0);
+            else if (ti > 0) rows[i] = *(const u32x4*)(halo + (((size_t)b * 32 + ti) * 3 + (trel + 3)) * 4096 + ch0);
+            else rows[i] = (u32x4){0u, 0u, 0u, 0u};
+        }
+        __syncthreads();
+        float p0[8], p1[8], p2[8];
+        unpack8(rows[0], p0); unpack8(rows[1], p1); unpack8(rows[2], p2);
+#pragma unroll
+        for (int e = 0; e < 16; ++e) {
+            float cur[8]; unpack8(rows[3 + e], cur);
+            float y[8];
+#pragma unroll
+            for (int k = 0; k < 8; ++k) { const float v = cbias[k] + cw[0][k] * p0[k] + cw[1][k] * p1[k] + cw[2][k] * p2[k] + cw[3][k] * cur[k]; y[k] = silu_f(v); }
+            u32x4 pk; pk.x = cvt_pk_bf16(y[0], y[1]); pk.y = cvt_pk_bf16(y[2], y[3]); pk.z = cvt_pk_bf16(y[4], y[5]); pk.w = cvt_pk_bf16(y[6], y[7]);
+            *(u32x4*)(proj + (rowt + seg * 16 + e) * NPROJ + 2048 + ch0) = pk;
+#pragma unroll
+            for (int k = 0; k < 8; ++k) { p0[k] = p1[k]; p1[k] = p2[k]; p2[k] = cur[k]; }
+        }
+    }
+}
+
 __device__ __forceinline__ void scan_prompt_item(LAS unsigned char* lds, int b, int h) {
     const KArgs ap = kargs();
 #define a (*ap)
@@ -409,19 +478,18 @@
     LAS bf16_t* XT = (LAS bf16_t*)(lds + L_XT); LAS bf16_t* BS = (LAS bf16_t*)(lds + L_BS); LAS bf16_t* CS = (LAS bf16_t*)(lds + L_CS);
     LAS bf16_t* BWT = (LAS bf16_t*)(lds + L_BWT); LAS bf16_t* LS = (LAS bf16_t*)(lds + L_LS); LAS bf16_t* HB = (LAS bf16_t*)(lds + L_HB);
     LAS bf16_t* ZS = (LAS bf16_t*)(lds + L_ZS); LAS float* DTS = (LAS float*)(lds + L_DT); LAS float* ACS = (LAS float*)(lds + L_AC);
-    const int cgi = tid % 40, seg = tid / 40, s0 = seg * 6;
-    const bool conv_on = (s0 < 64);
-    const int colbase = (cgi < 8) ? (2048 + h * 64 + cgi * 8) : (cgi < 24) ? (4096 + g * 128 + (cgi - 8) * 8) : (5120 + g * 128 + (cgi - 24) * 8);
-    float cw[4][8], cbias[8];
-    {
-        const float* cwp = a.in[11] + (colbase - 2048); const float* cbp = a.in[12] + (colbase - 2048);
-#pragma unroll
-        for (int k = 0; k < 4; ++k)
-#pragma unroll
-            for (int e = 0; e < 8; ++e) cw[k][e] = cwp[k * 4096 + e];
-#pragma unroll
-        for (int e = 0; e < 8; ++e) cbias[e] = cbp[e];
-    }
+    const int sx = tid >> 3, qx = tid & 7, sb = tid >> 4, qb = tid & 15;
+    const bf16_t* px = proj + (size_t)(r0 + sx) * NPROJ + 2048 + h * 64 + qx * 8;
+    const bf16_t* pz = proj + (size_t)(r0 + sx) * NPROJ + h * 64 + qx * 8;
+    const bf16_t* pb = proj + (size_t)(r0 + sb) * NPROJ + 4096 + g * 128 + qb * 8;
+    const float* pd = dtraw + (size_t)(r0 + lane) * 32 + h;
+    u32x4 rx, rz, rb0, rb1, rc0, rc1; float rdt;
+#define SCAN_ISSUE(c_) do { const size_t o_ = (size_t)(c_) * 64 * NPROJ; \
+        rx = *(const u32x4*)(px + o_); rz = *(const u32x4*)(pz + o_); \
+        rb0 = *(const u32x4*)(pb + o_); rb1 = *(const u32x4*)(pb + o_ + (size_t)32 * NPROJ); \
+        rc0 = *(const u32x4*)(pb + o_ + 1024); rc1 = *(const u32x4*)(pb + o_ + (size_t)32 * NPROJ + 1024); \
+        rdt = pd[(size_t)(c_) * 64 * 32]; } while (0)
+    SCAN_ISSUE(0);
     for (int i = tid; i < 64 * SW / 2; i += NTHR) ((LAS unsigned*)HB)[i] = 0u;
     f32x4 hacc[4];
 #pragma unroll
@@ -430,67 +498,32 @@
 #pragma unroll 1
     for (int c = 0; c < 32; ++c) {
         const int t0 = c * 64;
-        float dtl, acl, wgt;
         {
-            const float v = dtraw[(size_t)(r0 + t0 + lane) * 32 + h] + dtb;
-            dtl = (v > 20.f) ? v : log1pf(__expf(v));
+            const float v = rdt + dtb;
+            const float dtl = (v > 20.f) ? v : log1pf(__expf(v));
             float s = dtl * Ah;
 #pragma unroll
             for (int o = 1; o < 64; o <<= 1) { const float n = __shfl_up(s, o); if (lane >= o) s += n; }
-            acl = s;
             const float tot = __shfl(s, 63);
-            wgt = dtl * __expf(tot - acl);
-            if (w == 0) { DTS[lane] = dtl; ACS[lane] = acl; }
-        }
-        {
-            const int s = tid >> 3, q = tid & 7;
-            const u32x4 zv = *(const u32x4*)(proj + (size_t)(r0 + t0 + s) * NPROJ + h * 64 + q * 8);
-            *(LAS u32x4*)(ZS + s * SX + q * 8) = zv;
-        }
-        float wsh[6];
-#pragma unroll
-        for (int e = 0; e < 6; ++e) { const int si = s0 + e; wsh[e] = __shfl(wgt, si < 64 ? si : 63); }
-        if (conv_on) {
-            u32x4 rows[9];
-#pragma unroll
-            for (int i = 0; i < 9; ++i) {
-                const int t = t0 + s0 - 3 + i;
-                const int tc = t < 0 ? 0 : (t > 2047 ? 2047 : t);
-                u32x4 v = *(const u32x4*)(proj + (size_t)(r0 + tc) * NPROJ + colbase);
-                if (t < 0) v = (u32x4){0u, 0u, 0u, 0u};
-                rows[i] = v;
-            }
-            float p0[8], p1[8], p2[8];
-            unpack8(rows[0], p0); unpack8(rows[1], p1); unpack8(rows[2], p2);
-#pragma unroll
-            for (int e = 0; e < 6; ++e) {
-                const int s = s0 + e;
-                float cur[8]; unpack8(rows[3 + e], cur);
-                if (s < 64) {
-                    float y[8];
-#pragma unroll
-                    for (int k = 0; k < 8; ++k) { const float v = cbias[k] + cw[0][k] * p0[k] + cw[1][k] * p1[k] + cw[2][k] * p2[k] + cw[3][k] * cur[k]; y[k] = silu_f(v); }
-                    if (cgi < 8) {
-#pragma unroll
-                        for (int k = 0; k < 8; ++k) XT[(cgi * 8 + k) * SX + s] = (bf16_t)f2bf(y[k]);
-                    } else if (cgi < 24) {
-                        const int n0 = (cgi - 8) * 8;
-                        u32x4 pk; pk.x = pk2(y[0], y[1]); pk.y = pk2(y[2], y[3]); pk.z = pk2(y[4], y[5]); pk.w = pk2(y[6], y[7]);
-                        *(LAS u32x4*)(BS + s * SW + n0) = pk;
-                        const float ws_ = wsh[e];
-#pragma unroll
-                        for (int k = 0; k < 8; ++k) BWT[(n0 + k) * SX + s] = (bf16_t)f2bf(y[k] * ws_);
-                    } else {
-                        const int n0 = (cgi - 24) * 8;
-                        u32x4 pk; pk.x = pk2(y[0], y[1]); pk.y = pk2(y[2], y[3]); pk.z = pk2(y[4], y[5]); pk.w = pk2(y[6], y[7]);
-                        *(LAS u32x4*)(CS + s * SW + n0) = pk;
-                    }
-                }
-#pragma unroll
-                for (int k = 0; k < 8; ++k) { p0[k] = p1[k]; p1[k] = p2[k]; p2[k] = cur[k]; }
-            }
-        }
-        __syncthreads();
+            const float wgt = dtl * __expf(tot - s);
+            if (w == 0) { DTS[lane] = dtl; ACS[lane] = s; }
+            const float wb0 = __shfl(wgt, sb), wb1 = __shfl(wgt, sb + 32);
+            {
+                const unsigned xw[4] = {rx.x, rx.y, rx.z, rx.w};
+#pragma unroll
+                for (int k = 0; k < 4; ++k) { XT[(qx * 8 + 2 * k) * SX + sx] = (bf16_t)(xw[k] & 0xffffu); XT[(qx * 8 + 2 * k + 1) * SX + sx] = (bf16_t)(xw[k] >> 16); }
+            }
+            *(LAS u32x4*)(ZS + sx * SX + qx * 8) = rz;
+            *(LAS u32x4*)(BS + sb * SW + qb * 8) = rb0; *(LAS u32x4*)(BS + (sb + 32) * SW + qb * 8) = rb1;
+            *(LAS u32x4*)(CS + sb * SW + qb * 8) = rc0; *(LAS u32x4*)(CS + (sb + 32) * SW + qb * 8) = rc1;
+            {
+                float f0[8], f1[8]; unpack8(rb0, f0); unpack8(rb1, f1);
+#pragma unroll
+                for (int k = 0; k < 8; ++k) { BWT[(qb * 8 + k) * SX + sb] = (bf16_t)f2bf(f0[k] * wb0); BWT[(qb * 8 + k) * SX + sb + 32] = (bf16_t)f2bf(f1[k] * wb1); }
+            }
+        }
+        { const int cn = (c + 1 < 32) ? (c + 1) : c; SCAN_ISSUE(cn); }
+        lds_barrier();
         {
             const int lt = w >> 1;
 #pragma unroll
@@ -514,7 +547,7 @@
                 }
             }
         }
-        __syncthreads();
+        lds_barrier();
         {
             const int lt = w >> 1; float ssr[4] = {0.f, 0.f, 0.f, 0.f};
 #pragma unroll
@@ -567,7 +600,7 @@
                 }
             }
         }
-        __syncthreads();
+        lds_barrier();
         {
             const int pt = w >> 1;
 #pragma unroll
@@ -578,6 +611,7 @@
             }
         }
     }
+#undef SCAN_ISSUE
     {
         float* so = a.out + O_SSMP + (size_t)(b * 32 + h) * 64 * 128;
         const int pt = w >> 1;
@@ -592,81 +626,96 @@
 }
 
 constexpr int LS_X = 0, LS_B = LS_X + 8 * 64 * 4, LS_C = LS_B + 8 * 128 * 4, LS_DT = LS_C + 8 * 128 * 4, LS_Y = LS_DT + 64, LS_END = LS_Y + 8 * 64 * 4;
-__device__ __forceinline__ void scan_sample_item(LAS unsigned char* lds, int b, int h) {
+__device__ __forceinline__ void scan_sample_all(LAS unsigned char* lds, int G, int bid) {
     const KArgs ap = kargs();
-#define a (*ap)
     int tid_ = threadIdx.x; asm volatile("" : "+v"(tid_));
     const int tid = tid_, lane = tid & 63, w = tid >> 6;
-    const int g = h >> 2;
-    unsigned char* ws = a.ws;
+    unsigned char* ws = ap->ws;
     const bf16_t* proj = (const bf16_t*)(ws + WS_R1);
     const float* dtraw = (const float*)(ws + WS_DT);
     bf16_t* yg = (bf16_t*)(ws + WS_YG); float* yss = (float*)(ws + WS_YSS);
-    const int r0 = MP + b * 8;
-    const float Ah = -__expf(a.in[14][h]), Dh = a.in[15][h];
     LAS float* XS = (LAS float*)(lds + LS_X); LAS float* BSs = (LAS float*)(lds + LS_B); LAS float* CSs = (LAS float*)(lds + LS_C);
     LAS float* DTs = (LAS float*)(lds + LS_DT); LAS float* YS = (LAS float*)(lds + LS_Y);
     const int p = tid >> 3, nb = (tid & 7) * 16;
-    const float* hin = a.in[2] + ((size_t)(b * 32 + h) * 64 + p) * 128 + nb;
-    f32x4 hs[4];
-#pragma unroll
-    for (int i = 0; i < 4; ++i) hs[i] = *(const f32x4*)(hin + 4 * i);
-    if (tid < 320) {
-        const int col = (tid < 64) ? (2048 + h * 64 + tid) : (tid < 192) ? (4096 + g * 128 + (tid - 64)) : (5120 + g * 128 + (tid - 192));
-        const int ch = col - 2048;
-        const float w0 = a.in[11][ch], w1 = a.in[11][4096 + ch], w2 = a.in[11][8192 + ch], w3 = a.in[11][12288 + ch], bb = a.in[12][ch];
-        const float* cs = a.in[3] + (size_t)b * 3 * 4096 + ch;
-        float q0 = cs[0], q1 = cs[4096], q2 = cs[8192];
-        LAS float* dst = (tid < 64) ? (XS + tid) : (tid < 192) ? (BSs + (tid - 64)) : (CSs + (tid - 192));
-        const int dstride = (tid < 64) ? 64 : 128;
+    const bool conv_t = tid < 320, dt_t = (tid >= 320 && tid < 328);
+    const int crel = (tid < 64) ? tid : (tid < 192) ? (tid - 64) : (tid - 192);
+    LAS float* cdst = (tid < 64) ? (XS + tid) : (tid < 192) ? (BSs + (tid - 64)) : (CSs + (tid - 192));
+    const int dstride = (tid < 64) ? 64 : 128;
+    int it = bid; if (it >= 4096) return;
+    f32x4 hn[4]; float cin[11], wn[5], dtn = 0.f, zn;
+#pragma unroll
+    for (int i = 0; i < 11; ++i) cin[i] = 0.f;
+#pragma unroll
+    for (int i = 0; i < 5; ++i) wn[i] = 0.f;
+#define SAMPLE_ISSUE(it_) do { const int b_ = (it_) >> 5, h_ = (it_) & 31, g_ = h_ >> 2, r0_ = MP + b_ * 8; \
+        const float* hin_ = ap->in[2] + ((size_t)(b_ * 32 + h_) * 64 + p) * 128 + nb; \
+        _Pragma("unroll") for (int i_ = 0; i_ < 4; ++i_) hn[i_] = *(const f32x4*)(hin_ + 4 * i_); \
+        if (conv_t) { const int col_ = (tid < 64) ? (2048 + h_ * 64 + crel) : (tid < 192) ? (4096 + g_ * 128 + crel) : (5120 + g_ * 128 + crel); const int ch_ = col_ - 2048; \
+            const float* cwp_ = ap->in[11] + ch_; wn[0] = cwp_[0]; wn[1] = cwp_[4096]; wn[2] = cwp_[8192]; wn[3] = cwp_[12288]; wn[4] = ap->in[12][ch_]; \
+            const float* cs_ = ap->in[3] + (size_t)b_ * 3 * 4096 + ch_; cin[0] = cs_[0]; cin[1] = cs_[4096]; cin[2] = cs_[8192]; \
+            _Pragma("unroll") for (int t_ = 0; t_ < 8; ++t_) cin[3 + t_] = bf1(proj[(size_t)(r0_ + t_) * NPROJ + col_]); } \
+        else if (dt_t) { dtn = dtraw[(size_t)(r0_ + tid - 320) * 32 + h_] + ap->in[13][h_]; } \
+        zn = bf1(proj[(size_t)(r0_ + w) * NPROJ + h_ * 64 + lane]); } while (0)
+    SAMPLE_ISSUE(it);
+#pragma unroll 1
+    for (; it < 4096; it += G) {
+        const int b = it >> 5, h = it & 31, r0 = MP + b * 8;
+        const float Ah = -__expf(ap->in[14][h]), Dh = ap->in[15][h];
+        f32x4 hs[4];
+#pragma unroll
+        for (int i = 0; i < 4; ++i) hs[i] = hn[i];
+        const float zc = zn;
+        lds_barrier();
+        if (conv_t) {
+            float q0 = cin[0], q1 = cin[1], q2 = cin[2];
+#pragma unroll
+            for (int t = 0; t < 8; ++t) {
+                const float cur = cin[3 + t];
+                const float v = wn[4] + wn[0] * q0 + wn[1] * q1 + wn[2] * q2 + wn[3] * cur;
+                cdst[t * dstride] = silu_f(v);
+                q0 = q1; q1 = q2; q2 = cur;
+            }
+        } else if (dt_t) {
+            DTs[tid - 320] = (dtn > 20.f) ? dtn : log1pf(__expf(dtn));
+        }
+        { const int itn = (it + G < 4096) ? (it + G) : it; SAMPLE_ISSUE(itn); }
+        lds_barrier();
 #pragma unroll
         for (int t = 0; t < 8; ++t) {
-            const float cur = bf1(proj[(size_t)(r0 + t) * NPROJ + col]);
-            const float v = bb + w0 * q0 + w1 * q1 + w2 * q2 + w3 * cur;
-            dst[t * dstride] = silu_f(v);
-            q0 = q1; q1 = q2; q2 = cur;
-        }
-    } else if (tid < 328) {
-        const int t = tid - 320;
-        const float v = dtraw[(size_t)(r0 + t) * 32 + h] + a.in[13][h];
-        DTs[t] = (v > 20.f) ? v : log1pf(__expf(v));
-    }
-    __syncthreads();
-#pragma unroll
-    for (int t = 0; t < 8; ++t) {
-        const float dt = DTs[t], dec = __expf(dt * Ah), xv = XS[t * 64 + p] * dt;
-        float yp = 0.f;
-#pragma unroll
-        for (int i = 0; i < 4; ++i) {
-            const f32x4 bv = *(const LAS f32x4*)(BSs + t * 128 + nb + 4 * i);
-            const f32x4 cv = *(const LAS f32x4*)(CSs + t * 128 + nb + 4 * i);
-            hs[i] = hs[i] * dec + bv * xv;
-            yp += (hs[i][0] * cv[0] + hs[i][1] * cv[1]) + (hs[i][2] * cv[2] + hs[i][3] * cv[3]);
-        }
-        yp += __shfl_xor(yp, 1); yp += __shfl_xor(yp, 2); yp += __shfl_xor(yp, 4);
-        if ((tid & 7) == 0) YS[t * 64 + p] = yp;
-    }
-    {
-        float* so = a.out + O_SSMS + ((size_t)(b * 32 + h) * 64 + p) * 128 + nb;
-#pragma unroll
-        for (int i = 0; i < 4; ++i) *(f32x4*)(so + 4 * i) = hs[i];
-    }
-    __syncthreads();
-    {
-        const int t = w;
-        const float y = YS[t * 64 + lane] + Dh * XS[t * 64 + lane];
-        const float z = bf1(proj[(size_t)(r0 + t) * NPROJ + h * 64 + lane]);
-        const float yv = y * silu_f(z);
-        yg[(size_t)(r0 + t) * DI + h * 64 + lane] = (bf16_t)f2bf(yv);
-        const float s = wave_sum(yv * yv);
-        if (lane < 2) yss[(size_t)(r0 + t) * 64 + h * 2 + lane] = (lane == 0) ? s : 0.f;
-    }
-#undef a
+            const float dt = DTs[t], dec = __expf(dt * Ah), xv = XS[t * 64 + p] * dt;
+            float yp = 0.f;
+#pragma unroll
+            for (int i = 0; i < 4; ++i) {
+                const f32x4 bv = *(const LAS f32x4*)(BSs + t * 128 + nb + 4 * i);
+                const f32x4 cv = *(const LAS f32x4*)(CSs + t * 128 + nb + 4 * i);
+                hs[i] = hs[i] * dec + bv * xv;
+                yp += (hs[i][0] * cv[0] + hs[i][1] * cv[1]) + (hs[i][2] * cv[2] + hs[i][3] * cv[3]);
+            }
+            yp += __shfl_xor(yp, 1); yp += __shfl_xor(yp, 2); yp += __shfl_xor(yp, 4);
+            if ((tid & 7) == 0) YS[t * 64 + p] = yp;
+        }
+        {
+            float* so = ap->out + O_SSMS + ((size_t)(b * 32 + h) * 64 + p) * 128 + nb;
+#pragma unroll
+            for (int i = 0; i < 4; ++i) *(f32x4*)(so + 4 * i) = hs[i];
+        }
+        lds_barrier();
+        {
+            const int t = w;
+            const float y = YS[t * 64 + lane] + Dh * XS[t * 64 + lane];
+            const float yv = y * silu_f(zc);
+            yg[(size_t)(r0 + t) * DI + h * 64 + lane] = (bf16_t)f2bf(yv);
+            const float s = wave_sum(yv * yv);
+            if (lane < 2) yss[(size_t)(r0 + t) * 64 + h * 2 + lane] = (lane == 0) ? s : 0.f;
+        }
+    }
+#undef SAMPLE_ISSUE
 }
 
 __device__ __forceinline__ void phase_scan(LAS unsigned char* lds, int G, int bid) {
     for (int it = bid; it < 256; it += G) { __syncthreads(); scan_prompt_item(lds, it >> 5, it & 31); }
-    for (int it = bid; it < 4096; it += G) { __syncthreads(); scan_sample_item(lds, it >> 5, it & 31); }
+    __syncthreads();
+    scan_sample_all(lds, G, bid);
 }
 
 __device__ __forceinline__ void phase_ynorm(int G, int bid) {
@@ -772,7 +821,7 @@
 }
 __device__ __forceinline__ void run_proj(LAS unsigned char* lds, int G, int bid) {
     const KArgs ap = kargs(); unsigned char* ws = ap->ws;
-    EpiProj e; e.proj = (bf16_t*)(ws + WS_R1); e.dtraw = (float*)(ws + WS_DT); e.ssq = (const float*)(ws + WS_SSQ); e.convp = ap->out + O_CONVP; e.convs = ap->out + O_CONVS;
+    EpiProj e; e.proj = (bf16_t*)(ws + WS_R1); e.dtraw = (float*)(ws + WS_DT); e.ssq = (const float*)(ws + WS_SSQ); e.convp = ap->out + O_CONVP; e.convs = ap->out + O_CONVS; e.halo = (bf16_t*)(ws + WS_HALO);
     Order S; S.init(MT / BM, NINP / BM, G, bid);
     gemm_phase(lds, (const bf16_t*)(ws + WS_XB), DM, 0, (const bf16_t*)(ws + WS_WIN), DM, S, e);
 }
@@ -806,6 +855,8 @@
         grid.sync();
         if (f == 0) {
             run_proj(lds, G, bid);
+            grid.sync();
+            phase_conv(G, bid);
             grid.sync();
             phase_scan(lds, G, bid);
             grid.sync();
```

New measurement: 3.149 ms. 10.9% less time.
